# Performance work log

Hardware: AMD Instinct MI355X
Metric: run time of the kernel (lower is better)

Reference implementation:

```python
"""Hybrid streaming-encoder trunk: 2 interleaved post-norm (DeepNorm) residual layers.

Layer i uses token mixer (i mod 2): 0 = Griffin recurrent block (causal depthwise conv + RG-LRU),
1 = RWKV-7 time mixing (data-dependent decay, vector-valued delta-rule state update).
Every layer is followed by a PEER product-key single-neuron expert channel mixer.
Each sub-layer: x <- LayerNorm(alpha * x + f(x)), alpha = (2*DEPTH)^(1/4).
All mixers are strictly causal (forward recurrences, left-padded conv, one-step token shift),
which satisfies the chunk-causal constraint for chunks of CHUNK frames.

Input  x: (BATCH, SEQ, D_MODEL) float32
Output  : (BATCH, SEQ, D_MODEL)
"""
import jax, jax.numpy as jnp
from jax import lax

D_MODEL = 1024
BATCH = 8
SEQ = 2048
DEPTH = 2

N_MIXERS = 2
N_RGLRU_LAYERS = (DEPTH + 1) // 2
N_RWKV_LAYERS = DEPTH // 2

RG_WIDTH = ((4 * D_MODEL // 3 + 127) // 128) * 128
RG_HEADS = 16
RG_BLOCK = RG_WIDTH // RG_HEADS
RG_CONV = 4
RG_C = 8.0

RWKV_HEAD = 64
RWKV_HEADS = D_MODEL // RWKV_HEAD
RWKV_DECAY_LORA = 64
RWKV_AAA_LORA = 64
RWKV_GATE_LORA = 128
RWKV_GN_EPS = 64e-5
RWKV_L2_EPS = 1e-12

PEER_HEADS = 8
PEER_NKEYS = 128
PEER_EXPERTS = PEER_NKEYS * PEER_NKEYS
PEER_DKEY = 256
PEER_DHALF = PEER_DKEY // 2
PEER_TOPK = 16
PEER_BLOCK = 128

DEEPNORM_ALPHA = (2 * DEPTH) ** 0.25
DEEPNORM_BETA = (8 * DEPTH) ** -0.25
LN_EPS = 1e-5


def layer_norm(x, g, b):
    xf = x.astype(jnp.float32)
    mu = jnp.mean(xf, axis=-1, keepdims=True)
    var = jnp.mean(jnp.square(xf - mu), axis=-1, keepdims=True)
    return ((xf - mu) * lax.rsqrt(var + LN_EPS) * g + b).astype(x.dtype)


def causal_depthwise_conv(x, w, b):
    y = lax.conv_general_dilated(
        x, w[:, None, :], window_strides=(1,), padding=[(RG_CONV - 1, 0)],
        dimension_numbers=("NWC", "WIO", "NWC"), feature_group_count=x.shape[-1])
    return y + b


def _linear_recurrence_combine(left, right):
    a_l, b_l = left
    a_r, b_r = right
    return a_l * a_r, a_r * b_l + b_r


def rglru_mixer(x, w_in, conv_w, conv_b, w_a, b_a, w_x, b_x, lam, w_out):
    """Griffin recurrent block. x: (B,S,D) -> (B,S,D)."""
    bsz, s, _ = x.shape
    h = x @ w_in
    gate_branch = jax.nn.gelu(h[..., :RG_WIDTH])
    xc = causal_depthwise_conv(h[..., RG_WIDTH:], conv_w, conv_b)
    xh = xc.reshape(bsz, s, RG_HEADS, RG_BLOCK).astype(jnp.float32)
    r = jax.nn.sigmoid(jnp.einsum("bshi,hij->bshj", xh, w_a.astype(jnp.float32)) + b_a)
    i = jax.nn.sigmoid(jnp.einsum("bshi,hij->bshj", xh, w_x.astype(jnp.float32)) + b_x)
    log_a = -RG_C * jax.nn.softplus(-lam.astype(jnp.float32)) * r
    a = jnp.exp(log_a)
    u = jnp.sqrt(-jnp.expm1(2.0 * log_a)) * (i * xh)
    _, hs = lax.associative_scan(_linear_recurrence_combine, (a, u), axis=1)
    y = (hs.reshape(bsz, s, RG_WIDTH) * gate_branch).astype(x.dtype)
    return y @ w_out


def _rwkv7_step(state, inp):
    r_t, w_t, k_t, v_t, a_t, b_t = inp
    sa = jnp.einsum("bhvk,bhk->bhv", state, a_t)
    state = (state * w_t[:, :, None, :] + sa[..., None] * b_t[:, :, None, :]
             + v_t[..., None] * k_t[:, :, None, :])
    return state, jnp.einsum("bhvk,bhk->bhv", state, r_t)


def rwkv7_time_mix(x, mix, w_r, w_k, w_v, w0, w1, w2, a0, a1, a2, g1, g2,
                   k_k, k_a, r_k, lnx_g, lnx_b, w_o):
    """RWKV-7 time mixing. x: (B,S,D) -> (B,S,D)."""
    bsz, s, d = x.shape
    xx = jnp.pad(x, ((0, 0), (1, 0), (0, 0)))[:, :-1] - x
    xr, xw, xk, xv, xa, xg = (x + xx * mix[m] for m in range(6))
    r = xr @ w_r
    k = xk @ w_k
    v = xv @ w_v
    w_log = -jax.nn.softplus(-(w0 + jnp.tanh(xw @ w1) @ w2)) - 0.5
    a = jax.nn.sigmoid(a0 + (xa @ a1) @ a2)
    g = jax.nn.sigmoid(xg @ g1) @ g2

    def heads(t):
        return t.reshape(bsz, s, RWKV_HEADS, RWKV_HEAD).astype(jnp.float32)

    r, w_log, k, v, a = heads(r), heads(w_log), heads(k), heads(v), heads(a)
    kk = k * k_k.reshape(RWKV_HEADS, RWKV_HEAD).astype(jnp.float32)
    kk = kk / jnp.maximum(jnp.sqrt(jnp.sum(kk * kk, axis=-1, keepdims=True)), RWKV_L2_EPS)
    k = k * (1.0 + (a - 1.0) * k_a.reshape(RWKV_HEADS, RWKV_HEAD).astype(jnp.float32))
    decay = jnp.exp(-jnp.exp(w_log))
    seq = tuple(jnp.moveaxis(t, 1, 0) for t in (r, decay, k, v, -kk, kk * a))
    state0 = jnp.zeros((bsz, RWKV_HEADS, RWKV_HEAD, RWKV_HEAD), jnp.float32)
    _, o = lax.scan(_rwkv7_step, state0, seq)
    o = jnp.moveaxis(o, 0, 1)
    mu = jnp.mean(o, axis=-1, keepdims=True)
    var = jnp.mean(jnp.square(o - mu), axis=-1, keepdims=True)
    o = ((o - mu) * lax.rsqrt(var + RWKV_GN_EPS)).reshape(bsz, s, d) * lnx_g + lnx_b
    bonus = jnp.sum(r * k * r_k.astype(jnp.float32), axis=-1, keepdims=True) * v
    o = o + bonus.reshape(bsz, s, d)
    return (o * g).astype(x.dtype) @ w_o


def peer_channel_mix(x, w_q, sub_keys, u, v):
    """PEER: product-key retrieval of single-neuron experts. x: (B,S,D) -> (B,S,D)."""
    bsz, s, d = x.shape
    n_tok = bsz * s
    n_blk = n_tok // PEER_BLOCK
    xt = x.reshape(n_tok, d)
    q = (xt @ w_q).reshape(n_blk, PEER_BLOCK, PEER_HEADS, 2, PEER_DHALF)
    keys = sub_keys.astype(jnp.float32)

    def block(args):
        xb, qb = args
        sc = jnp.einsum("thpd,hpnd->thpn", qb.astype(jnp.float32), keys)
        sv, si = lax.top_k(sc, PEER_TOPK)
        comb = (sv[:, :, 0, :, None] + sv[:, :, 1, None, :]).reshape(
            PEER_BLOCK, PEER_HEADS, PEER_TOPK * PEER_TOPK)
        cv, ci = lax.top_k(comb, PEER_TOPK)
        i0 = jnp.take_along_axis(si[:, :, 0], ci // PEER_TOPK, axis=-1)
        i1 = jnp.take_along_axis(si[:, :, 1], ci % PEER_TOPK, axis=-1)
        eid = i0 * PEER_NKEYS + i1
        gate = jax.nn.softmax(cv, axis=-1)
        u_sel = u[eid]
        v_sel = v[eid]
        act = jax.nn.gelu(jnp.einsum("td,thkd->thk", xb, u_sel).astype(jnp.float32))
        coef = (gate * act).astype(xb.dtype)
        return jnp.einsum("thk,thkd->td", coef, v_sel)

    y = lax.map(block, (xt.reshape(n_blk, PEER_BLOCK, d), q))
    return y.reshape(bsz, s, d)


def setup_inputs(seed: int = 0) -> dict:
    key = jax.random.key(seed)
    ks = jax.random.split(key, 40)
    f32 = jnp.float32
    D, W, H, Bk = D_MODEL, RG_WIDTH, RG_HEADS, RG_BLOCK
    nA, nB = N_RGLRU_LAYERS, N_RWKV_LAYERS
    nrm = lambda k, shape, scale: jax.random.normal(k, shape, f32) * scale

    x = jax.random.normal(ks[0], (BATCH, SEQ, D), f32)
    rg_w_in = nrm(ks[1], (nA, D, 2 * W), D ** -0.5)
    rg_conv_w = nrm(ks[2], (nA, RG_CONV, W), RG_CONV ** -0.5)
    rg_conv_b = nrm(ks[3], (nA, W), 0.01)
    rg_w_a = nrm(ks[4], (nA, H, Bk, Bk), Bk ** -0.5)
    rg_b_a = nrm(ks[5], (nA, H, Bk), 0.01)
    rg_w_x = nrm(ks[6], (nA, H, Bk, Bk), Bk ** -0.5)
    rg_b_x = nrm(ks[7], (nA, H, Bk), 0.01)
    a_pow = jax.random.uniform(ks[8], (nA, H, Bk), f32, 0.9, 0.999) ** (1.0 / RG_C)
    rg_lambda = jnp.log(a_pow) - jnp.log1p(-a_pow)
    rg_w_out = nrm(ks[9], (nA, W, D), DEEPNORM_BETA * W ** -0.5)
    rw_mix = jax.random.uniform(ks[10], (nB, 6, D), f32)
    rw_w_r = nrm(ks[11], (nB, D, D), D ** -0.5)
    rw_w_k = nrm(ks[12], (nB, D, D), D ** -0.5)
    rw_w_v = nrm(ks[13], (nB, D, D), D ** -0.5)
    rw_w0 = jax.random.uniform(ks[14], (nB, D), f32, -5.0, -0.5)
    rw_w1 = nrm(ks[15], (nB, D, RWKV_DECAY_LORA), D ** -0.5)
    rw_w2 = nrm(ks[16], (nB, RWKV_DECAY_LORA, D), 0.1 * RWKV_DECAY_LORA ** -0.5)
    rw_a0 = nrm(ks[17], (nB, D), 0.1)
    rw_a1 = nrm(ks[18], (nB, D, RWKV_AAA_LORA), D ** -0.5)
    rw_a2 = nrm(ks[19], (nB, RWKV_AAA_LORA, D), 0.5 * RWKV_AAA_LORA ** -0.5)
    rw_g1 = nrm(ks[20], (nB, D, RWKV_GATE_LORA), D ** -0.5)
    rw_g2 = nrm(ks[21], (nB, RWKV_GATE_LORA, D), RWKV_GATE_LORA ** -0.5)
    rw_k_k = 0.85 + nrm(ks[22], (nB, D), 0.05)
    rw_k_a = 1.0 + nrm(ks[23], (nB, D), 0.05)
    rw_r_k = nrm(ks[24], (nB, RWKV_HEADS, RWKV_HEAD), 0.1)
    rw_lnx_g = 1.0 + nrm(ks[25], (nB, D), 0.01)
    rw_lnx_b = nrm(ks[26], (nB, D), 0.01)
    rw_w_o = nrm(ks[27], (nB, D, D), DEEPNORM_BETA * D ** -0.5)
    peer_w_q = nrm(ks[28], (DEPTH, D, PEER_HEADS * PEER_DKEY), D ** -0.5)
    peer_sub_keys = nrm(ks[29], (DEPTH, PEER_HEADS, 2, PEER_NKEYS, PEER_DHALF), PEER_DHALF ** -0.5)
    peer_u = nrm(ks[30], (DEPTH, PEER_EXPERTS, D), D ** -0.5)
    peer_v = nrm(ks[31], (DEPTH, PEER_EXPERTS, D), DEEPNORM_BETA * PEER_HEADS ** -0.5)
    ln_g = 1.0 + nrm(ks[32], (DEPTH, 2, D), 0.01)
    ln_b = nrm(ks[33], (DEPTH, 2, D), 0.01)
    return {
        "x": x,
        "rg_w_in": rg_w_in, "rg_conv_w": rg_conv_w, "rg_conv_b": rg_conv_b,
        "rg_w_a": rg_w_a, "rg_b_a": rg_b_a, "rg_w_x": rg_w_x, "rg_b_x": rg_b_x,
        "rg_lambda": rg_lambda, "rg_w_out": rg_w_out,
        "rw_mix": rw_mix, "rw_w_r": rw_w_r, "rw_w_k": rw_w_k, "rw_w_v": rw_w_v,
        "rw_w0": rw_w0, "rw_w1": rw_w1, "rw_w2": rw_w2,
        "rw_a0": rw_a0, "rw_a1": rw_a1, "rw_a2": rw_a2,
        "rw_g1": rw_g1, "rw_g2": rw_g2, "rw_k_k": rw_k_k, "rw_k_a": rw_k_a,
        "rw_r_k": rw_r_k, "rw_lnx_g": rw_lnx_g, "rw_lnx_b": rw_lnx_b, "rw_w_o": rw_w_o,
        "peer_w_q": peer_w_q, "peer_sub_keys": peer_sub_keys, "peer_u": peer_u, "peer_v": peer_v,
        "ln_g": ln_g, "ln_b": ln_b,
    }


def reference(x, rg_w_in, rg_conv_w, rg_conv_b, rg_w_a, rg_b_a, rg_w_x, rg_b_x, rg_lambda, rg_w_out,
              rw_mix, rw_w_r, rw_w_k, rw_w_v, rw_w0, rw_w1, rw_w2, rw_a0, rw_a1, rw_a2,
              rw_g1, rw_g2, rw_k_k, rw_k_a, rw_r_k, rw_lnx_g, rw_lnx_b, rw_w_o,
              peer_w_q, peer_sub_keys, peer_u, peer_v, ln_g, ln_b):
    for i in range(DEPTH):
        j = i // N_MIXERS
        if i % N_MIXERS == 0:
            m = rglru_mixer(x, rg_w_in[j], rg_conv_w[j], rg_conv_b[j], rg_w_a[j], rg_b_a[j],
                            rg_w_x[j], rg_b_x[j], rg_lambda[j], rg_w_out[j])
        else:
            m = rwkv7_time_mix(x, rw_mix[j], rw_w_r[j], rw_w_k[j], rw_w_v[j], rw_w0[j], rw_w1[j],
                               rw_w2[j], rw_a0[j], rw_a1[j], rw_a2[j], rw_g1[j], rw_g2[j],
                               rw_k_k[j], rw_k_a[j], rw_r_k[j], rw_lnx_g[j], rw_lnx_b[j], rw_w_o[j])
        x = layer_norm(DEEPNORM_ALPHA * x + m, ln_g[i, 0], ln_b[i, 0])
        c = peer_channel_mix(x, peer_w_q[i], peer_sub_keys[i], peer_u[i], peer_v[i])
        x = layer_norm(DEEPNORM_ALPHA * x + c, ln_g[i, 1], ln_b[i, 1])
    return x
```

## Files before the change

kernel.hip:

```cpp
#include <hip/hip_runtime.h>
#include <cstdio>
#include <cstdint>

#define LAS __attribute__((address_space(3)))
#define GAS __attribute__((address_space(1)))
typedef unsigned short bf16_t;
typedef short bf16x8 __attribute__((ext_vector_type(8)));
typedef float f32x4 __attribute__((ext_vector_type(4)));
typedef float f32x2 __attribute__((ext_vector_type(2)));
typedef unsigned u32x4 __attribute__((ext_vector_type(4)));
typedef unsigned u32x2 __attribute__((ext_vector_type(2)));
typedef __bf16 bf16x2_t __attribute__((ext_vector_type(2)));

namespace mk {
constexpr int D = 1024, NB = 8, S = 2048, T = NB * S, W = 1408, NH = 16, HB = 88;
constexpr float ALPHA = 1.41421356237f, LN_EPS = 1e-5f;
constexpr int NWAVES = 8, NTHREADS = 512;

__device__ __forceinline__ unsigned f2bf(float f) { unsigned u = __builtin_bit_cast(unsigned, f); return (u + 0x7fffu + ((u >> 16) & 1u)) >> 16; }
__device__ __forceinline__ unsigned pk2(float lo, float hi) { return f2bf(lo) | (f2bf(hi) << 16); }
__device__ __forceinline__ float bf_lo(unsigned w) { return __builtin_bit_cast(float, w << 16); }
__device__ __forceinline__ float bf_hi(unsigned w) { return __builtin_bit_cast(float, w & 0xffff0000u); }
__device__ __forceinline__ float ldbf(const bf16_t* p) { return __builtin_bit_cast(float, ((unsigned)*p) << 16); }
__device__ __forceinline__ unsigned cvt_pk_bf16(float lo, float hi) { unsigned r; asm volatile("v_cvt_pk_bf16_f32 %0, %1, %2" : "=v"(r) : "v"(lo), "v"(hi)); return r; }
__device__ __forceinline__ unsigned cvt_pk_bf16_c(float lo, float hi) { f32x2 v = {lo, hi}; bf16x2_t b = __builtin_convertvector(v, bf16x2_t); return __builtin_bit_cast(unsigned, b); }
__device__ __forceinline__ float fast_exp(float x) { return __builtin_amdgcn_exp2f(x * 1.44269504089f); }
__device__ __forceinline__ float fast_rcp(float x) { return __builtin_amdgcn_rcpf(x); }
__device__ __forceinline__ float fast_sigmoid(float x) { return fast_rcp(1.f + fast_exp(-x)); }
__device__ __forceinline__ float fast_tanh(float x) { float e = fast_exp(-2.f * fabsf(x)); float t = (1.f - e) * fast_rcp(1.f + e); return x < 0.f ? -t : t; }
__device__ __forceinline__ float gelu_tanh(float x) { const float c = 0.7978845608028654f; float u = c * (x + 0.044715f * x * x * x); return x * fast_sigmoid(2.f * u); }
__device__ __forceinline__ float softplus_f(float x) { return x > 15.f ? x : __logf(1.f + fast_exp(x)); }
__device__ __forceinline__ int lane_id() { return (int)__builtin_amdgcn_mbcnt_hi(~0u, __builtin_amdgcn_mbcnt_lo(~0u, 0u)); }
__device__ __forceinline__ float wave_sum(float v) {
#pragma unroll
    for (int o = 1; o < 64; o <<= 1) v += __shfl_xor(v, o);
    return v;
}
template <int CTRL> __device__ __forceinline__ float dpp_f(float v) { return __builtin_bit_cast(float, __builtin_amdgcn_update_dpp(0, __builtin_bit_cast(int, v), CTRL, 0xf, 0xf, false)); }
#define DPP_QP_1032 0xB1
#define DPP_QP_2301 0x4E
#define DPP_ROW_HALF_MIRROR 0x141
#define DPP_ROW_MIRROR 0x140
#define DPP_ROW_ROR(n) (0x120 + (n))
__device__ __forceinline__ float sum8(float v) { v += dpp_f<DPP_QP_1032>(v); v += dpp_f<DPP_QP_2301>(v); v += dpp_f<DPP_ROW_HALF_MIRROR>(v); return v; }
__device__ __forceinline__ float sum16(float v) { v = sum8(v); v += dpp_f<DPP_ROW_ROR(8)>(v); return v; }

#define XB_TMO      128
#define XB_XCNT(j)  (256  + 64 * (j))
#define XB_XSUB(j)  (1280 + 64 * (j))
#define XB_XGEN(j)  (2304 + 64 * (j))
#define XB_TOP      3328
#define XB_TOPGEN   3392
#define XCD_BAR_WORDS 3456
#define XB_SPIN_CAP (1u << 20)
__device__ __forceinline__ unsigned xb_ld(unsigned* p)              { return __hip_atomic_load(p, __ATOMIC_RELAXED, __HIP_MEMORY_SCOPE_AGENT); }
__device__ __forceinline__ unsigned xb_add(unsigned* p, unsigned v) { return __hip_atomic_fetch_add(p, v, __ATOMIC_RELAXED, __HIP_MEMORY_SCOPE_AGENT); }
__device__ __forceinline__ unsigned xb_xcc_id() { return (unsigned)__builtin_amdgcn_s_getreg((3 << 11) | 20) & 0xFu; }
#define XB_SPIN(cond, bar) do { unsigned _sp = 0; while (cond) { __builtin_amdgcn_s_sleep(1); \
    if ((++_sp & 255u) == 0u) { if (xb_ld(&(bar)[XB_TMO])) break; if (_sp > XB_SPIN_CAP) { atomicAdd(&(bar)[XB_TMO], 1u); break; } } } } while (0)
struct XcdBarrier { unsigned* bar; unsigned x; volatile LAS unsigned* st; };
__device__ __forceinline__ XcdBarrier xcd_barrier_post(unsigned* bar, volatile LAS unsigned* st) {
    XcdBarrier b; b.bar = bar; b.x = xb_xcc_id(); b.st = st;
    if (threadIdx.x == 0) (void)xb_add(&bar[XB_XCNT(b.x)], 1u);
    return b;
}
__device__ __forceinline__ void xcd_barrier_complete(unsigned* bar, unsigned x, unsigned& nloc, unsigned& nx) {
    const unsigned G = gridDim.x * gridDim.y * gridDim.z;
    unsigned sum, cnt, mine, sp = 0u;
    for (;;) {
        sum = 0u; cnt = 0u; mine = 0u;
#pragma unroll
        for (unsigned j = 0; j < 16; ++j) { const unsigned c = xb_ld(&bar[XB_XCNT(j)]); sum += c; cnt += (c > 0u) ? 1u : 0u; mine = (j == x) ? c : mine; }
        if (sum == G) break;
        __builtin_amdgcn_s_sleep(1);
        if ((++sp & 255u) == 0u) { if (xb_ld(&bar[XB_TMO])) break; if (sp > XB_SPIN_CAP) { atomicAdd(&bar[XB_TMO], 1u); break; } }
    }
    nloc = mine > 0u ? mine : 1u; nx = cnt > 0u ? cnt : 1u;
}
__device__ __forceinline__ void xcd_barrier(const XcdBarrier& b, const bool leader) {
    asm volatile("s_waitcnt vmcnt(0)" ::: "memory");
    __syncthreads();
    if (leader) {
        unsigned* bar = b.bar;
        __builtin_amdgcn_s_waitcnt(0);
        unsigned nloc = b.st[0], nx = b.st[1];
        if (nloc == 0u) { xcd_barrier_complete(bar, b.x, nloc, nx); b.st[0] = nloc; b.st[1] = nx; }
        const unsigned old = xb_add(&bar[XB_XSUB(b.x)], 1u);
        const unsigned gen = old / nloc;
        if (old + 1u == (gen + 1u) * nloc) {
            __builtin_amdgcn_fence(__ATOMIC_RELEASE, "agent");
            asm volatile("s_waitcnt vmcnt(0)" ::: "memory");
            const unsigned og = xb_add(&bar[XB_TOP], 1u);
            const unsigned tg = og / nx;
            if (og + 1u == (tg + 1u) * nx) xb_add(&bar[XB_TOPGEN], 1u);
            else XB_SPIN(xb_ld(&bar[XB_TOPGEN]) == tg, bar);
            __builtin_amdgcn_fence(__ATOMIC_ACQUIRE, "agent");
            xb_add(&bar[XB_XGEN(b.x)], 1u);
            asm volatile("s_waitcnt vmcnt(0)" ::: "memory");
        } else {
            XB_SPIN(xb_ld(&bar[XB_XGEN(b.x)]) == gen, bar);
            __builtin_amdgcn_fence(__ATOMIC_ACQUIRE, "agent");
            asm volatile("s_waitcnt vmcnt(0)" ::: "memory");
        }
    }
    __syncthreads();
}

namespace pg8 {
constexpr int BM = 256, BK = 64, HALF = 128, HTB = HALF * BK * 2, STAGE_BYTES = 8 * HTB, NXCD = 8, WGM = 8;
__host__ __device__ __forceinline__ int lds_byte(int r, int c) { const int st = (r >> 4) * 2 + (c >> 5), rr = r & 15, cc = c & 31, ob = rr * 64 + cc * 2; return st * 1024 + (ob ^ (((ob >> 9) & 1) << 5)); }
__host__ __device__ __forceinline__ void stage_rc(int b, int& R, int& C) { const int st = b / 1024, sb = b % 1024, swz = sb ^ (((sb >> 9) & 1) << 5); R = (st >> 1) * 16 + swz / 64; C = (st & 1) * 32 + (swz % 64) / 2; }
__host__ __device__ __forceinline__ int perm32(int rho) { const int n = rho >> 4, i = rho & 15; return 8 * (i >> 2) + 4 * n + (i & 3); }

struct Unit { const char* A; const char* B; int pm, pn; };
template <class P> struct Order {
    int nM, nN, nwg, G, c; P p;
    __device__ __forceinline__ void init(int nM_, int nN_, int G_, int c_, const P& p_) { nM = nM_; nN = nN_; nwg = nM * nN; G = G_; c = c_; p = p_; }
    __device__ __forceinline__ bool next(int i, Unit& u) const {
        const long L = (long)i * G + c; if (L >= nwg) return false;
        int wgid = (int)L; { const int q = nwg / NXCD, r = nwg % NXCD, xcd = wgid % NXCD, off = wgid / NXCD; wgid = (xcd < r ? xcd * (q + 1) : r * (q + 1) + (xcd - r) * q) + off; }
        const int nig = WGM * nN, gid = wgid / nig, fm = gid * WGM, gsz = (nM - fm) < WGM ? (nM - fm) : WGM;
        u.pm = fm + ((wgid % nig) % gsz); u.pn = (wgid % nig) / gsz; p.locate(u); return true;
    }
};

template <class Epi, class Sched, bool ALIGN_EPI, bool SP2>
__device__ __forceinline__ void gemm_phase(LAS unsigned char* lds, const int tid, const int lda, const int ldb, const int K, const Sched& S, const Epi& E) {
    const int wid = __builtin_amdgcn_readfirstlane(tid >> 6), lane = tid & 63, wr = wid >> 2, wc = wid & 3, fr = lane & 15, fq = lane >> 4;
    const int nt = K / BK;
    unsigned voffA[2], voffB[2];
#pragma unroll
    for (int i = 0; i < 2; ++i) { int R, C; stage_rc(tid * 16 + i * 8192, R, C); const int Rb = Epi::PERM ? ((R & ~31) + perm32(R & 31)) : R;
        voffA[i] = (unsigned)(R * lda + C) * 2u; voffB[i] = (unsigned)(Rb * ldb + C) * 2u; }
    const size_t kstep = (size_t)(BK * 2);
    const size_t hstepA = (size_t)HALF * lda * 2, hstepB = (size_t)HALF * ldb * 2;
    const unsigned ldsw = (unsigned)wid * 1024u;
    const int aoff = lds_byte(wr * 64 + fr, fq * 8), boff = lds_byte(wc * 32 + fr, fq * 8);
#define PG8_SA(b, h) (((b) * 2 + (h)) * HTB)
#define PG8_SB(b, h) ((4 + (b) * 2 + (h)) * HTB)
#define PG8_STAGE(bufoff, gbase, voff) do { _Pragma("unroll") for (int _i = 0; _i < 2; ++_i) \
        __builtin_amdgcn_global_load_lds((const unsigned*)((const char*)(gbase) + (voff)[_i]), (LAS unsigned*)(lds + (bufoff) + ldsw + _i * 8192), 16, 0, 0); } while (0)
#define PG8_LDA(dst, b, h) do { _Pragma("unroll") for (int m = 0; m < 4; ++m) _Pragma("unroll") for (int k = 0; k < 2; ++k) dst[m][k] = *(const LAS bf16x8*)(lds + PG8_SA(b, h) + aoff + m * 2048 + k * 1024); } while (0)
#define PG8_LDB(dst, b, h) do { _Pragma("unroll") for (int n = 0; n < 2; ++n) _Pragma("unroll") for (int k = 0; k < 2; ++k) dst[n][k] = *(const LAS bf16x8*)(lds + PG8_SB(b, h) + boff + n * 2048 + k * 1024); } while (0)
#define PG8_MMA(ai, bj, At, Bt) do { __builtin_amdgcn_s_setprio(1); _Pragma("unroll") for (int m = 0; m < 4; ++m) _Pragma("unroll") for (int n = 0; n < 2; ++n) _Pragma("unroll") for (int k = 0; k < 2; ++k) \
        acc[ai][bj][m][n] = __builtin_amdgcn_mfma_f32_16x16x32_bf16(Bt[n][k], At[m][k], acc[ai][bj][m][n], 0, 0, 0); __builtin_amdgcn_s_setprio(0); } while (0)
#define PG8_WAIT_V(n) asm volatile("s_waitcnt vmcnt(" #n ")" ::: "memory")
#define PG8_WAIT_L(n) asm volatile("s_waitcnt lgkmcnt(" #n ")" ::: "memory")
#define PG8_BAR __builtin_amdgcn_s_barrier()
#define PG8_SCHED __builtin_amdgcn_sched_barrier(0)
    Unit cur, nxt; int ui = 0;
    if (!S.next(0, cur)) return;
    f32x4 acc[2][2][4][2];
#pragma unroll
    for (int a = 0; a < 2; ++a)
#pragma unroll
        for (int b = 0; b < 2; ++b)
#pragma unroll
            for (int m = 0; m < 4; ++m)
#pragma unroll
                for (int n = 0; n < 2; ++n) acc[a][b][m][n] = (f32x4){0.f, 0.f, 0.f, 0.f};
    bf16x8 At[4][2], B0[2][2], B1[2][2];
    const char* cA = cur.A; const char* cB = cur.B;
    if constexpr (SP2) {
        PG8_STAGE(PG8_SB(0, 0), cB, voffB); PG8_STAGE(PG8_SB(0, 1), cB + hstepB, voffB); PG8_STAGE(PG8_SA(0, 0), cA, voffA); PG8_STAGE(PG8_SA(0, 1), cA + hstepA, voffA);
        if (wr == 1) PG8_BAR;
        PG8_WAIT_V(2); PG8_BAR;
        PG8_STAGE(PG8_SB(1, 0), cB + kstep, voffB); PG8_STAGE(PG8_SA(1, 0), cA + kstep, voffA); PG8_STAGE(PG8_SB(1, 1), cB + hstepB + kstep, voffB);
        PG8_WAIT_V(6); PG8_BAR;
    } else {
        PG8_STAGE(PG8_SB(0, 0), cB, voffB); PG8_STAGE(PG8_SA(0, 0), cA, voffA); PG8_STAGE(PG8_SB(0, 1), cB + hstepB, voffB); PG8_STAGE(PG8_SA(0, 1), cA + hstepA, voffA);
        if (wr == 1) PG8_BAR;
        PG8_WAIT_V(4); PG8_BAR;
        PG8_STAGE(PG8_SB(1, 0), cB + kstep, voffB); PG8_STAGE(PG8_SA(1, 0), cA + kstep, voffA); PG8_STAGE(PG8_SB(1, 1), cB + hstepB + kstep, voffB);
        PG8_WAIT_V(6); PG8_BAR;
    }
    for (;;) {
        const bool has_next = S.next(ui + 1, nxt);
        const char* nA = has_next ? nxt.A : cA; const char* nB = has_next ? nxt.B : cB;
#pragma unroll 1
        for (int t = 0; t < nt; t += 2) {
            const bool last = (t == nt - 2);
            const char* a1 = cA + (size_t)(t + 1) * kstep;
            const char* a2 = last ? nA : cA + (size_t)(t + 2) * kstep; const char* b2 = last ? nB : cB + (size_t)(t + 2) * kstep;
            const char* a3 = a2 + kstep; const char* b3 = b2 + kstep;
            if constexpr (SP2) {
            PG8_LDB(B0, 0, 0); PG8_LDB(B1, 0, 1); PG8_SCHED; PG8_LDA(At, 0, 0); PG8_STAGE(PG8_SA(1, 1), a1 + hstepA, voffA);
            PG8_WAIT_V(8); PG8_WAIT_L(0); PG8_BAR; PG8_MMA(0, 0, At, B0); PG8_MMA(0, 1, At, B1); PG8_BAR; PG8_SCHED;
            PG8_LDA(At, 0, 1); PG8_STAGE(PG8_SB(0, 0), b2, voffB); PG8_STAGE(PG8_SB(0, 1), b2 + hstepB, voffB); PG8_STAGE(PG8_SA(0, 0), a2, voffA);
            PG8_WAIT_V(8); PG8_WAIT_L(0); PG8_BAR; PG8_MMA(1, 0, At, B0); PG8_MMA(1, 1, At, B1); PG8_BAR; PG8_SCHED;
            PG8_LDB(B0, 1, 0); PG8_LDB(B1, 1, 1); PG8_SCHED; PG8_LDA(At, 1, 0); PG8_STAGE(PG8_SA(0, 1), a2 + hstepA, voffA);
            PG8_WAIT_V(8); PG8_WAIT_L(0); PG8_BAR; PG8_MMA(0, 0, At, B0); PG8_MMA(0, 1, At, B1); PG8_BAR; PG8_SCHED;
            PG8_LDA(At, 1, 1); PG8_STAGE(PG8_SB(1, 0), b3, voffB); PG8_STAGE(PG8_SB(1, 1), b3 + hstepB, voffB); PG8_STAGE(PG8_SA(1, 0), a3, voffA);
            PG8_WAIT_V(8); PG8_WAIT_L(0); PG8_BAR; PG8_MMA(1, 0, At, B0); PG8_MMA(1, 1, At, B1); PG8_BAR; PG8_SCHED;
            } else {
            PG8_LDB(B0, 0, 0); PG8_SCHED; PG8_LDA(At, 0, 0); PG8_STAGE(PG8_SA(1, 1), a1 + hstepA, voffA);
            PG8_WAIT_L(8); PG8_BAR; PG8_WAIT_L(0); PG8_MMA(0, 0, At, B0); PG8_BAR; PG8_SCHED;
            PG8_LDB(B1, 0, 1); PG8_STAGE(PG8_SB(0, 0), b2, voffB);
            PG8_BAR; PG8_WAIT_L(0); PG8_MMA(0, 1, At, B1); PG8_BAR;
            PG8_LDA(At, 0, 1); PG8_STAGE(PG8_SA(0, 0), a2, voffA);
            PG8_BAR; PG8_WAIT_L(0); PG8_MMA(1, 0, At, B0); PG8_BAR; PG8_SCHED;
            PG8_STAGE(PG8_SB(0, 1), b2 + hstepB, voffB);
            PG8_WAIT_V(6); PG8_BAR; PG8_MMA(1, 1, At, B1); PG8_BAR;
            PG8_LDB(B0, 1, 0); PG8_SCHED; PG8_LDA(At, 1, 0); PG8_STAGE(PG8_SA(0, 1), a2 + hstepA, voffA);
            PG8_WAIT_L(8); PG8_BAR; PG8_WAIT_L(0); PG8_MMA(0, 0, At, B0); PG8_BAR; PG8_SCHED;
            PG8_LDB(B1, 1, 1); PG8_STAGE(PG8_SB(1, 0), b3, voffB);
            PG8_BAR; PG8_WAIT_L(0); PG8_MMA(0, 1, At, B1); PG8_BAR;
            PG8_LDA(At, 1, 1); PG8_STAGE(PG8_SA(1, 0), a3, voffA);
            PG8_BAR; PG8_WAIT_L(0); PG8_MMA(1, 0, At, B0); PG8_BAR; PG8_SCHED;
            PG8_STAGE(PG8_SB(1, 1), b3 + hstepB, voffB);
            PG8_WAIT_V(6); PG8_BAR; PG8_MMA(1, 1, At, B1); PG8_BAR;
            }
        }
        if constexpr (ALIGN_EPI) { if (wr == 0) PG8_BAR; }
        { int l_e = lane_id(); asm volatile("" : "+v"(l_e)); E(acc, cur, wr, wc, l_e & 15, l_e >> 4); }
        if (!has_next) break;
#pragma unroll
        for (int a = 0; a < 2; ++a)
#pragma unroll
            for (int b = 0; b < 2; ++b)
#pragma unroll
                for (int m = 0; m < 4; ++m)
#pragma unroll
                    for (int n = 0; n < 2; ++n) acc[a][b][m][n] = (f32x4){0.f, 0.f, 0.f, 0.f};
        cur = nxt; cA = nA; cB = nB; ++ui;
        if constexpr (ALIGN_EPI) { if (wr == 1) PG8_BAR; }
    }
    PG8_WAIT_V(0);
    if constexpr (!ALIGN_EPI) { if (wr == 0) PG8_BAR; }
    PG8_BAR;
#undef PG8_SA
#undef PG8_SB
#undef PG8_STAGE
#undef PG8_LDA
#undef PG8_LDB
#undef PG8_MMA
#undef PG8_WAIT_V
#undef PG8_WAIT_L
#undef PG8_BAR
#undef PG8_SCHED
}
}
}
namespace mk {
constexpr size_t MiB = 1u << 20;
constexpr size_t WS_CTL = 0, CTL_ZERO_BYTES = 65536;
constexpr size_t WS_WIN = 1 * MiB, WS_WG = 7 * MiB, WS_WOUT = 10 * MiB, WS_WPEER = 13 * MiB, WS_WRKV = 21 * MiB, WS_WL2 = 29 * MiB, WS_WO = 31 * MiB, WS_VEC = 33 * MiB;
constexpr size_t WS_UB = 34 * MiB, WS_VB = 66 * MiB;
constexpr size_t WS_X0B = 98 * MiB, WS_GATE = 130 * MiB, WS_H2 = 174 * MiB, WS_XC = 218 * MiB, WS_A = 262 * MiB, WS_U = 350 * MiB, WS_AGG = 438 * MiB;
constexpr size_t WS_Y = WS_H2, WS_Z0 = WS_A, WS_XF = 350 * MiB, WS_XB0 = 98 * MiB;
constexpr size_t WS_SC0 = 130 * MiB, WS_EID0 = 258 * MiB, WS_GW0 = 266 * MiB;
constexpr size_t WS_MIX = 34 * MiB, WS_R = 226 * MiB, WS_K = 258 * MiB, WS_V = 290 * MiB, WS_LORA = 322 * MiB, WS_WDEC = 98 * MiB, WS_AA = 162 * MiB, WS_G = 194 * MiB, WS_OG = WS_R;
constexpr size_t WS_Z1 = 98 * MiB, WS_XB1 = 162 * MiB;
constexpr size_t WS_SC1 = 194 * MiB, WS_EID1 = 322 * MiB, WS_GW1 = 330 * MiB;
constexpr size_t WS_PART0 = 130 * MiB, WS_ZP0 = 194 * MiB, WS_PART1 = 194 * MiB, WS_ZP1 = 258 * MiB;
constexpr size_t WS_DBG = 444 * MiB, WS_END = 512 * MiB;
constexpr int CW_BAR = 4096;
constexpr int LDS_BYTES = 163840, MISC_OFF = LDS_BYTES - 256;

struct Args { const float* in[34]; float* out; unsigned char* ws; int ph_lo, ph_hi; };

struct Frame {
    LAS unsigned char* lds; volatile LAS unsigned* MISC; unsigned* ctl; unsigned char* ws;
    int tid, lane, wave, vcu, G, gw, NGW, bx;
    float* out;
};
#define LDS_WAIT() asm volatile("s_waitcnt lgkmcnt(0)" ::: "memory")

__device__ __forceinline__ void transpose_item(const float* W, int K, int N, bf16_t* WT, int ldt, int row_off, int col_off, LAS float* scr, int item, int lane) {
    const int nblk = N / 32, kb = item / nblk, nb = item % nblk, k0 = 64 * kb, n0 = 32 * nb;
#pragma unroll 8
    for (int i = 0; i < 32; ++i) { const int kk = 2 * i + (lane >> 5); scr[kk * 33 + (lane & 31)] = W[(size_t)(k0 + kk) * N + n0 + (lane & 31)]; }
    LDS_WAIT(); asm volatile("" ::: "memory");
    const int c = lane & 7;
#pragma unroll
    for (int j = 0; j < 4; ++j) { const int n = (lane >> 3) + 8 * j; const LAS float* s = scr + (8 * c) * 33 + n;
        u32x4 o; o.x = pk2(s[0 * 33], s[1 * 33]); o.y = pk2(s[2 * 33], s[3 * 33]); o.z = pk2(s[4 * 33], s[5 * 33]); o.w = pk2(s[6 * 33], s[7 * 33]);
        *(u32x4*)(WT + (size_t)(row_off + n0 + n) * ldt + col_off + k0 + 8 * c) = o; }
    LDS_WAIT(); asm volatile("" ::: "memory");
    (void)K;
}
__device__ __forceinline__ int gates_koff(int q) { int s = 128 * (q > 0 ? q - 1 : 0); return s > 1024 ? 1024 : s; }

__device__ __forceinline__ void cvt_stream(const float* src, bf16_t* dst, size_t n8, size_t w, size_t nw) {
    for (size_t i = w; i < n8; i += nw) { const f32x4 a = *(const f32x4*)(src + i * 8), b = *(const f32x4*)(src + i * 8 + 4);
        u32x4 o; o.x = pk2(a.x, a.y); o.y = pk2(a.z, a.w); o.z = pk2(b.x, b.y); o.w = pk2(b.z, b.w); *(u32x4*)(dst + i * 8) = o; }
}

__device__ __forceinline__ void cvt_stream_fp8(const float* src, unsigned char* dst, size_t n16, size_t w, size_t nw, float scale) {
    for (size_t i = w; i < n16; i += nw) { const f32x4 a = *(const f32x4*)(src + i * 16) * scale, b = *(const f32x4*)(src + i * 16 + 4) * scale, c = *(const f32x4*)(src + i * 16 + 8) * scale, d = *(const f32x4*)(src + i * 16 + 12) * scale;
        u32x4 o; int t;
        t = __builtin_amdgcn_cvt_pk_fp8_f32(a.x, a.y, 0, false); o.x = (unsigned)__builtin_amdgcn_cvt_pk_fp8_f32(a.z, a.w, t, true);
        t = __builtin_amdgcn_cvt_pk_fp8_f32(b.x, b.y, 0, false); o.y = (unsigned)__builtin_amdgcn_cvt_pk_fp8_f32(b.z, b.w, t, true);
        t = __builtin_amdgcn_cvt_pk_fp8_f32(c.x, c.y, 0, false); o.z = (unsigned)__builtin_amdgcn_cvt_pk_fp8_f32(c.z, c.w, t, true);
        t = __builtin_amdgcn_cvt_pk_fp8_f32(d.x, d.y, 0, false); o.w = (unsigned)__builtin_amdgcn_cvt_pk_fp8_f32(d.z, d.w, t, true);
        *(u32x4*)(dst + ((i & 63) >> 3) * ((size_t)16384 * 128) + (i >> 6) * 128 + (i & 7) * 16) = o; }
}
constexpr float U_SCALE = 256.f, V_SCALE = 32.f;

__device__ __forceinline__ void p0_prologue(Frame& F, const Args& args) {
    LAS float* scr = (LAS float*)(F.lds + F.wave * 16384);
    const int gw = F.gw, NGW = F.NGW, lane = F.lane;
    bf16_t* Win_t = (bf16_t*)(F.ws + WS_WIN); bf16_t* Wout_t = (bf16_t*)(F.ws + WS_WOUT); bf16_t* Wrkv_t = (bf16_t*)(F.ws + WS_WRKV); bf16_t* Wl2_t = (bf16_t*)(F.ws + WS_WL2); bf16_t* Wo_t = (bf16_t*)(F.ws + WS_WO);
    for (int it = gw; it < 16 * 88; it += NGW) transpose_item(args.in[1], 1024, 2816, Win_t, 1024, 0, 0, scr, it, lane);
    for (int it = gw; it < 22 * 32; it += NGW) transpose_item(args.in[9], 1408, 1024, Wout_t, 1408, 0, 0, scr, it, lane);
    for (int it = gw; it < 512; it += NGW) transpose_item(args.in[11], 1024, 1024, Wrkv_t, 1024, 0, 0, scr, it, lane);
    for (int it = gw; it < 512; it += NGW) transpose_item(args.in[12], 1024, 1024, Wrkv_t, 1024, 1024, 0, scr, it, lane);
    for (int it = gw; it < 512; it += NGW) transpose_item(args.in[13], 1024, 1024, Wrkv_t, 1024, 2048, 0, scr, it, lane);
    for (int it = gw; it < 32; it += NGW) transpose_item(args.in[15], 1024, 64, Wrkv_t, 1024, 3072, 0, scr, it, lane);
    for (int it = gw; it < 32; it += NGW) transpose_item(args.in[18], 1024, 64, Wrkv_t, 1024, 3328, 0, scr, it, lane);
    for (int it = gw; it < 64; it += NGW) transpose_item(args.in[20], 1024, 128, Wrkv_t, 1024, 3584, 0, scr, it, lane);
    for (int it = gw; it < 512; it += NGW) transpose_item(args.in[27], 1024, 1024, Wo_t, 1024, 0, 0, scr, it, lane);
    for (int it = gw; it < 32; it += NGW) transpose_item(args.in[16], 64, 1024, Wl2_t, 256, 0, 0, scr, it, lane);
    for (int it = gw; it < 32; it += NGW) transpose_item(args.in[19], 64, 1024, Wl2_t, 256, 1024, 64, scr, it, lane);
    for (int it = gw; it < 64; it += NGW) transpose_item(args.in[21], 128, 1024, Wl2_t, 256, 2048, 128, scr, it, lane);
    const size_t gt = (size_t)gw * 64 + lane, NGT = (size_t)NGW * 64;
    const u32x4 z4 = {0u, 0u, 0u, 0u};
    for (size_t i = gt; i < (size_t)768 * 128; i += NGT) {
        const int row = 3072 + (int)(i / 128), r = row - 3072; const bool data = (r < 64) || (r >= 256 && r < 320) || (r >= 512 && r < 640);
        if (!data) *(u32x4*)(Wrkv_t + (size_t)row * 1024 + (i % 128) * 8) = z4; }
    for (size_t i = gt; i < (size_t)3072 * 32; i += NGT) {
        const int row = (int)(i / 32), c8 = (int)(i % 32) * 8, g = row >> 10; const int lo = g == 0 ? 0 : (g == 1 ? 64 : 128), hi = g == 0 ? 64 : (g == 1 ? 128 : 256);
        if (c8 < lo || c8 >= hi) *(u32x4*)(Wl2_t + (size_t)row * 256 + c8) = z4; }
    { bf16_t* Wg_t = (bf16_t*)(F.ws + WS_WG);
      for (size_t i = gt; i < (size_t)2816 * 48; i += NGT) {
          const int row = (int)(i / 48), k8 = (int)(i % 48) * 8, q = row >> 8, r = row & 255, gs = r >> 7, ch = 128 * q + (r & 127), h = ch / HB, j = ch % HB;
          const float* w = (gs ? args.in[6] : args.in[4]) + (size_t)h * HB * HB; const int kg0 = gates_koff(q) + k8;
          float v[8];
#pragma unroll
          for (int e = 0; e < 8; ++e) { const int kg = kg0 + e; v[e] = (kg / HB == h) ? w[(kg % HB) * HB + j] : 0.f; }
          u32x4 o; o.x = pk2(v[0], v[1]); o.y = pk2(v[2], v[3]); o.z = pk2(v[4], v[5]); o.w = pk2(v[6], v[7]);
          *(u32x4*)(Wg_t + (size_t)row * 384 + k8) = o; } }
    for (int it = gw; it < 4096; it += NGW) {
        const int layer = it >> 11, hp = (it >> 7) & 15, n0 = ((it >> 4) & 7) * 16, k0 = (it & 15) * 64;
        const float* keys = args.in[29] + ((size_t)layer * 16 + hp) * 128 * 128; const float* wq = args.in[28] + (size_t)layer * 1024 * 2048 + hp * 128;
        bf16_t* We = (bf16_t*)(F.ws + WS_WPEER) + (size_t)layer * 2048 * 1024;
        f32x4 acc[4];
#pragma unroll
        for (int s = 0; s < 4; ++s) acc[s] = (f32x4){0.f, 0.f, 0.f, 0.f};
        const int li = lane & 15, q = lane >> 4;
        for (int dc = 0; dc < 8; ++dc) {
            const int d = 16 * dc + 4 * q;
            const f32x4 a = *(const f32x4*)(keys + (size_t)(n0 + li) * 128 + d);
            f32x4 b[4];
#pragma unroll
            for (int s = 0; s < 4; ++s) b[s] = *(const f32x4*)(wq + (size_t)(k0 + 16 * s + li) * 2048 + d);
#pragma unroll
            for (int e = 0; e < 4; ++e)
#pragma unroll
                for (int s = 0; s < 4; ++s) acc[s] = __builtin_amdgcn_mfma_f32_16x16x4f32(a[e], b[s][e], acc[s], 0, 0, 0);
        }
#pragma unroll
        for (int s = 0; s < 4; ++s)
#pragma unroll
            for (int r = 0; r < 4; ++r) We[(size_t)(hp * 128 + n0 + 4 * q + r) * 1024 + k0 + 16 * s + li] = (bf16_t)f2bf(acc[s][r]);
    }
    cvt_stream(args.in[0], (bf16_t*)(F.ws + WS_X0B), (size_t)T * D / 8, gt, NGT);
    cvt_stream_fp8(args.in[30], F.ws + WS_UB, (size_t)16384 * D / 16, gt, NGT, U_SCALE);
    cvt_stream_fp8(args.in[31], F.ws + WS_VB, (size_t)16384 * D / 16, gt, NGT, V_SCALE);
    { float* sl = (float*)(F.ws + WS_VEC); for (size_t i = gt; i < (size_t)W; i += NGT) { const float l = args.in[8][i]; sl[i] = -8.f * (l < -15.f ? -l : log1pf(expf(-l))); } }
}

struct ProbPlain { const char* A; const char* B; size_t strideA, strideB;
    __device__ __forceinline__ void locate(pg8::Unit& u) const { u.A = A + (size_t)u.pm * strideA; u.B = B + (size_t)u.pn * strideB; } };
struct ProbGates { const char* A; const char* B;
    __device__ __forceinline__ void locate(pg8::Unit& u) const { u.A = A + (size_t)u.pm * (256 * W * 2) + gates_koff(u.pn) * 2; u.B = B + (size_t)u.pn * (256 * 384 * 2); } };
struct ProbRkv { const char* mix; const char* B;
    __device__ __forceinline__ void locate(pg8::Unit& u) const { const int pn = u.pn; const int j = pn < 4 ? 0 : (pn < 8 ? 2 : (pn < 12 ? 3 : (pn == 12 ? 1 : (pn == 13 ? 4 : 5))));
        u.A = mix + (size_t)j * ((size_t)T * D * 2) + (size_t)u.pm * (256 * D * 2); u.B = B + (size_t)pn * (256 * D * 2); } };

struct EpiWin { static constexpr bool PERM = true; bf16_t* gate; bf16_t* h2;
    __device__ __forceinline__ void operator()(const f32x4 (&acc)[2][2][4][2], const pg8::Unit& u, int wr, int wc, int fr, int fq) const {
        const int row0 = u.pm * 256 + wr * 64 + fr;
#pragma unroll
        for (int bj = 0; bj < 2; ++bj) { const int hb = 2 * u.pn + bj; const bool isg = hb < 11; bf16_t* base = isg ? gate : h2; const int col = 128 * (isg ? hb : hb - 11) + wc * 32 + 8 * fq;
#pragma unroll
            for (int ai = 0; ai < 2; ++ai)
#pragma unroll
                for (int m = 0; m < 4; ++m) { f32x4 v0 = acc[ai][bj][m][0], v1 = acc[ai][bj][m][1];
                    if (isg) {
#pragma unroll
                        for (int j = 0; j < 4; ++j) { v0[j] = gelu_tanh(v0[j]); v1[j] = gelu_tanh(v1[j]); } }
                    u32x4 w; w.x = cvt_pk_bf16(v0[0], v0[1]); w.y = cvt_pk_bf16(v0[2], v0[3]); w.z = cvt_pk_bf16(v1[0], v1[1]); w.w = cvt_pk_bf16(v1[2], v1[3]);
                    *(u32x4*)(base + (size_t)(row0 + ai * 128 + m * 16) * W + col) = w; } }
    } };
struct EpiGates { static constexpr bool PERM = false; const bf16_t* xc; const float* sl; const float* ba; const float* bx; float* a; float* uo;
    __device__ __forceinline__ void operator()(const f32x4 (&acc)[2][2][4][2], const pg8::Unit& u, int wr, int wc, int fr, int fq) const {
        const int row0 = u.pm * 256 + wr * 64 + fr;
#pragma unroll
        for (int ai = 0; ai < 2; ++ai)
#pragma unroll
            for (int m = 0; m < 4; ++m) {
#pragma unroll
                for (int n = 0; n < 2; ++n) { const int c = 128 * u.pn + wc * 32 + 16 * n + 4 * fq; const size_t off = (size_t)(row0 + ai * 128 + m * 16) * W + c;
                    const f32x4 s4 = *(const f32x4*)(sl + c), ba4 = *(const f32x4*)(ba + c), bx4 = *(const f32x4*)(bx + c);
                    const u32x2 xw = *(const u32x2*)(xc + off);
                    const f32x4 pa = acc[ai][0][m][n] + ba4, px = acc[ai][1][m][n] + bx4; f32x4 av, uv; const f32x4 xs = {bf_lo(xw.x), bf_hi(xw.x), bf_lo(xw.y), bf_hi(xw.y)};
#pragma unroll
                    for (int j = 0; j < 4; ++j) { const float r = fast_sigmoid(pa[j]), ig = fast_sigmoid(px[j]); const float la = s4[j] * r; const float aa = fast_exp(la);
                        av[j] = aa; uv[j] = sqrtf(fmaxf(1.f - aa * aa, 0.f)) * ig * xs[j]; }
                    *(f32x4*)(a + off) = av; *(f32x4*)(uo + off) = uv; __builtin_amdgcn_sched_barrier(0); }
                asm volatile("" ::: "memory"); }
    } };
struct EpiRes { static constexpr bool PERM = false; const float* res; float* z;
    __device__ __forceinline__ void operator()(const f32x4 (&acc)[2][2][4][2], const pg8::Unit& u, int wr, int wc, int fr, int fq) const {
        const int row0 = u.pm * 256 + wr * 64 + fr, col0 = u.pn * 256 + wc * 32 + 4 * fq;
#pragma unroll
        for (int ai = 0; ai < 2; ++ai)
#pragma unroll
            for (int m = 0; m < 4; ++m) { const size_t off = (size_t)(row0 + ai * 128 + m * 16) * D + col0;
#pragma unroll
                for (int bj = 0; bj < 2; ++bj)
#pragma unroll
                    for (int n = 0; n < 2; ++n) { const f32x4 r4 = *(const f32x4*)(res + off + bj * 128 + n * 16); *(f32x4*)(z + off + bj * 128 + n * 16) = r4 * ALPHA + acc[ai][bj][m][n]; } }
    } };
struct EpiScores { static constexpr bool PERM = false; float* sc;
    __device__ __forceinline__ void operator()(const f32x4 (&acc)[2][2][4][2], const pg8::Unit& u, int wr, int wc, int fr, int fq) const {
#pragma unroll
        for (int ai = 0; ai < 2; ++ai) { const int tb = 4 * u.pm + 2 * ai + wr;
#pragma unroll
            for (int bj = 0; bj < 2; ++bj) { const int hp = 2 * u.pn + bj; float* base = sc + ((size_t)(tb * 16 + hp) * 128) * 64;
#pragma unroll
                for (int m = 0; m < 4; ++m) { const int tl = 16 * m + fr;
#pragma unroll
                    for (int n = 0; n < 2; ++n) { const int nn = 32 * wc + 16 * n + 4 * fq;
#pragma unroll
                        for (int j = 0; j < 4; ++j) base[(size_t)(nn + j) * 64 + tl] = acc[ai][bj][m][n][j]; } } } }
    } };
struct EpiRkv { static constexpr bool PERM = true; bf16_t* r; bf16_t* lora;
    __device__ __forceinline__ void operator()(const f32x4 (&acc)[2][2][4][2], const pg8::Unit& u, int wr, int wc, int fr, int fq) const {
        const int row0 = u.pm * 256 + wr * 64 + fr, pn = u.pn;
        if (pn < 12) { bf16_t* base = r + (size_t)(pn >> 2) * ((size_t)T * D); const int col0 = (pn & 3) * 256 + wc * 32 + 8 * fq;
#pragma unroll
            for (int ai = 0; ai < 2; ++ai)
#pragma unroll
                for (int m = 0; m < 4; ++m)
#pragma unroll
                    for (int bj = 0; bj < 2; ++bj) { const f32x4 v0 = acc[ai][bj][m][0], v1 = acc[ai][bj][m][1];
                        u32x4 w; w.x = cvt_pk_bf16(v0[0], v0[1]); w.y = cvt_pk_bf16(v0[2], v0[3]); w.z = cvt_pk_bf16(v1[0], v1[1]); w.w = cvt_pk_bf16(v1[2], v1[3]);
                        *(u32x4*)(base + (size_t)(row0 + ai * 128 + m * 16) * D + col0 + bj * 128) = w; }
        } else {
            const int kind = pn - 12;
            const int lim = kind == 2 ? 128 : 64, dst0 = kind == 0 ? 0 : (kind == 1 ? 64 : 128);
#pragma unroll
            for (int bj = 0; bj < 2; ++bj) { const int cl = 128 * bj + wc * 32 + 8 * fq; if (cl < lim) {
#pragma unroll
                for (int ai = 0; ai < 2; ++ai)
#pragma unroll
                    for (int m = 0; m < 4; ++m) { f32x4 v0 = acc[ai][bj][m][0], v1 = acc[ai][bj][m][1];
#pragma unroll
                        for (int j = 0; j < 4; ++j) { if (kind == 0) { v0[j] = fast_tanh(v0[j]); v1[j] = fast_tanh(v1[j]); } else if (kind == 2) { v0[j] = fast_sigmoid(v0[j]); v1[j] = fast_sigmoid(v1[j]); } }
                        u32x4 w; w.x = cvt_pk_bf16(v0[0], v0[1]); w.y = cvt_pk_bf16(v0[2], v0[3]); w.z = cvt_pk_bf16(v1[0], v1[1]); w.w = cvt_pk_bf16(v1[2], v1[3]);
                        *(u32x4*)(lora + (size_t)(row0 + ai * 128 + m * 16) * 256 + dst0 + cl) = w; } } }
        }
    } };
struct EpiLora2 { static constexpr bool PERM = true; float* wdec; bf16_t* aa; const float* w0; const float* a0;
    __device__ __forceinline__ void operator()(const f32x4 (&acc)[2][2][4][2], const pg8::Unit& u, int wr, int wc, int fr, int fq) const {
        const int row0 = u.pm * 256 + wr * 64 + fr, pn = u.pn, kind = pn >> 2;
#pragma unroll
        for (int bj = 0; bj < 2; ++bj) { const int col = (pn & 3) * 256 + 128 * bj + wc * 32 + 8 * fq;
            f32x4 c0 = {0.f, 0.f, 0.f, 0.f}, c1 = c0;
            if (kind == 0) { c0 = *(const f32x4*)(w0 + col); c1 = *(const f32x4*)(w0 + col + 4); } else if (kind == 1) { c0 = *(const f32x4*)(a0 + col); c1 = *(const f32x4*)(a0 + col + 4); }
#pragma unroll
            for (int ai = 0; ai < 2; ++ai)
#pragma unroll
                for (int m = 0; m < 4; ++m) { f32x4 v0 = acc[ai][bj][m][0] + c0, v1 = acc[ai][bj][m][1] + c1; const size_t off = (size_t)(row0 + ai * 128 + m * 16) * D + col;
                    if (kind == 0) {
#pragma unroll
                        for (int j = 0; j < 4; ++j) { v0[j] = fast_exp(-0.60653066f * fast_sigmoid(v0[j])); v1[j] = fast_exp(-0.60653066f * fast_sigmoid(v1[j])); }
                        *(f32x4*)(wdec + off) = v0; *(f32x4*)(wdec + off + 4) = v1;
                    } else {
                        if (kind == 1) {
#pragma unroll
                            for (int j = 0; j < 4; ++j) { v0[j] = fast_sigmoid(v0[j]); v1[j] = fast_sigmoid(v1[j]); } }
                        u32x4 w; w.x = cvt_pk_bf16(v0[0], v0[1]); w.y = cvt_pk_bf16(v0[2], v0[3]); w.z = cvt_pk_bf16(v1[0], v1[1]); w.w = cvt_pk_bf16(v1[2], v1[3]);
                        *(u32x4*)(aa + (size_t)(kind - 1) * ((size_t)T * D) + off) = w; }
                    __builtin_amdgcn_sched_barrier(0); } }
    } };

template <class Epi, class Prob>
__device__ __forceinline__ void run_gemm(Frame& F, int nM, int nN, int lda, int ldb, int K, const Prob& P, const Epi& E) {
    pg8::Order<Prob> S; S.init(nM, nN, F.G, F.bx, P);
    pg8::gemm_phase<Epi, pg8::Order<Prob>, true, true>(F.lds, F.tid, lda, ldb, K, S, E);
}

__device__ __forceinline__ void conv_phase(Frame& F, const float* cw, const float* cb) {
    const bf16_t* h2 = (const bf16_t*)(F.ws + WS_H2); bf16_t* xc = (bf16_t*)(F.ws + WS_XC);
    const size_t gt = (size_t)F.gw * 64 + F.lane, NGT = (size_t)F.NGW * 64;
    for (size_t i = gt; i < (size_t)T * (W / 8); i += NGT) {
        const int t = (int)(i / (W / 8)), c = (int)(i % (W / 8)) * 8, s = t & (S - 1);
        float acc[8];
        { const f32x4 b0 = *(const f32x4*)(cb + c), b1 = *(const f32x4*)(cb + c + 4); acc[0] = b0.x; acc[1] = b0.y; acc[2] = b0.z; acc[3] = b0.w; acc[4] = b1.x; acc[5] = b1.y; acc[6] = b1.z; acc[7] = b1.w; }
#pragma unroll
        for (int j = 0; j < 4; ++j) { if (s - 3 + j >= 0) {
            const u32x4 hv = *(const u32x4*)(h2 + (size_t)(t - 3 + j) * W + c); const f32x4 w0 = *(const f32x4*)(cw + j * W + c), w1 = *(const f32x4*)(cw + j * W + c + 4);
            acc[0] += w0.x * bf_lo(hv.x); acc[1] += w0.y * bf_hi(hv.x); acc[2] += w0.z * bf_lo(hv.y); acc[3] += w0.w * bf_hi(hv.y);
            acc[4] += w1.x * bf_lo(hv.z); acc[5] += w1.y * bf_hi(hv.z); acc[6] += w1.z * bf_lo(hv.w); acc[7] += w1.w * bf_hi(hv.w); } }
        u32x4 o; o.x = pk2(acc[0], acc[1]); o.y = pk2(acc[2], acc[3]); o.z = pk2(acc[4], acc[5]); o.w = pk2(acc[6], acc[7]);
        *(u32x4*)(xc + (size_t)t * W + c) = o;
    }
}
constexpr int RG_CH = 32, RG_NCH = S / RG_CH;
__device__ __forceinline__ void rgscan1_phase(Frame& F) {
    const float* a = (const float*)(F.ws + WS_A); const float* u = (const float*)(F.ws + WS_U); float* agg = (float*)(F.ws + WS_AGG);
    for (int it = F.gw; it < NB * RG_NCH * 11; it += F.NGW) {
        const int cg = it % 11, ch = (it / 11) % RG_NCH, b = it / (11 * RG_NCH), c = cg * 128 + 2 * F.lane; const size_t t0 = (size_t)b * S + (size_t)ch * RG_CH;
        f32x2 P = {1.f, 1.f}, H = {0.f, 0.f};
#pragma unroll 8
        for (int s = 0; s < RG_CH; ++s) { const f32x2 av = *(const f32x2*)(a + (t0 + s) * W + c), uv = *(const f32x2*)(u + (t0 + s) * W + c); H = av * H + uv; P = P * av; }
        const size_t o = (size_t)(b * RG_NCH + ch) * W + c; *(f32x2*)(agg + o) = P; *(f32x2*)(agg + o + (size_t)NB * RG_NCH * W) = H;
    }
}
__device__ __forceinline__ void rgscan2_phase(Frame& F) {
    const float* a = (const float*)(F.ws + WS_A); const float* u = (const float*)(F.ws + WS_U); const float* agg = (const float*)(F.ws + WS_AGG);
    const bf16_t* gate = (const bf16_t*)(F.ws + WS_GATE); bf16_t* y = (bf16_t*)(F.ws + WS_Y);
    for (int it = F.gw; it < NB * RG_NCH * 11; it += F.NGW) {
        const int cg = it % 11, ch = (it / 11) % RG_NCH, b = it / (11 * RG_NCH), c = cg * 128 + 2 * F.lane; const size_t t0 = (size_t)b * S + (size_t)ch * RG_CH;
        f32x2 H = {0.f, 0.f};
        for (int j = 0; j < ch; ++j) { const size_t o = (size_t)(b * RG_NCH + j) * W + c; const f32x2 Pj = *(const f32x2*)(agg + o), Hj = *(const f32x2*)(agg + o + (size_t)NB * RG_NCH * W); H = Pj * H + Hj; }
#pragma unroll 8
        for (int s = 0; s < RG_CH; ++s) { const size_t o = (t0 + s) * W + c; const f32x2 av = *(const f32x2*)(a + o), uv = *(const f32x2*)(u + o); H = av * H + uv;
            const unsigned gw_ = *(const unsigned*)(gate + o); *(unsigned*)(y + o) = pk2(H.x * bf_lo(gw_), H.y * bf_hi(gw_)); }
    }
}
__device__ __forceinline__ void ln_phase(Frame& F, const float* z, const float* g, const float* bb, float* xf, bf16_t* xb) {
    for (int m = F.gw; m < T; m += F.NGW) {
        const f32x4* zr = (const f32x4*)(z + (size_t)m * D) + F.lane; f32x4 v[4]; float s = 0.f;
#pragma unroll
        for (int j = 0; j < 4; ++j) { v[j] = zr[64 * j]; s += (v[j].x + v[j].y) + (v[j].z + v[j].w); }
        const float mean = wave_sum(s) * (1.f / D); float s2 = 0.f;
#pragma unroll
        for (int j = 0; j < 4; ++j) { v[j] = v[j] - mean; s2 += (v[j].x * v[j].x + v[j].y * v[j].y) + (v[j].z * v[j].z + v[j].w * v[j].w); }
        const float rstd = 1.f / sqrtf(wave_sum(s2) * (1.f / D) + LN_EPS);
#pragma unroll
        for (int j = 0; j < 4; ++j) { const int c = 4 * F.lane + 256 * j; const f32x4 o = v[j] * rstd * *(const f32x4*)(g + c) + *(const f32x4*)(bb + c);
            *(f32x4*)(xf + (size_t)m * D + c) = o; if (xb) { u32x2 w; w.x = pk2(o.x, o.y); w.y = pk2(o.z, o.w); *(u32x2*)(xb + (size_t)m * D + c) = w; } }
    }
}
__device__ __forceinline__ void ins16(float (&s)[16], float x) {
#pragma unroll
    for (int i = 0; i < 16; ++i) { const float hi = fmaxf(s[i], x); x = fminf(s[i], x); s[i] = hi; }
}
__device__ __forceinline__ void topk_phase(Frame& F, const float* sc, int* eid, float* gwt) {
    for (int it = F.gw; it < (T / 64) * 8; it += F.NGW) {
        const int tb = it >> 3, h = it & 7, t = tb * 64 + F.lane;
        float s0[16], s1[16];
#pragma unroll
        for (int i = 0; i < 16; ++i) { s0[i] = -__builtin_inff(); s1[i] = -__builtin_inff(); }
        const float* p0 = sc + ((size_t)(tb * 16 + 2 * h) * 128) * 64 + F.lane; const float* p1 = p0 + 128 * 64;
#pragma unroll 4
        for (int n = 0; n < 128; ++n) { const float v = p0[(size_t)n * 64]; ins16(s0, __builtin_bit_cast(float, (__builtin_bit_cast(unsigned, v) & ~127u) | (unsigned)(127 - n))); }
#pragma unroll 4
        for (int n = 0; n < 128; ++n) { const float v = p1[(size_t)n * 64]; ins16(s1, __builtin_bit_cast(float, (__builtin_bit_cast(unsigned, v) & ~127u) | (unsigned)(127 - n))); }
        float tt[16];
#pragma unroll
        for (int i = 0; i < 16; ++i) tt[i] = -__builtin_inff();
#pragma unroll
        for (int i = 0; i < 16; ++i)
#pragma unroll
            for (int j = 0; j < 16; ++j) if ((i + 1) * (j + 1) <= 16) { const float c = s0[i] + s1[j]; ins16(tt, __builtin_bit_cast(float, (__builtin_bit_cast(unsigned, c) & ~255u) | (unsigned)(255 - (i * 16 + j)))); }
        float e[16], sum = 0.f;
#pragma unroll
        for (int r = 0; r < 16; ++r) { e[r] = fast_exp(tt[r] - tt[0]); sum += e[r]; }
        const float inv = 1.f / sum;
        int ids[16];
#pragma unroll
        for (int r = 0; r < 16; ++r) { const unsigned code = 255u - (__builtin_bit_cast(unsigned, tt[r]) & 255u); const unsigned ci = code >> 4, cj = code & 15u; unsigned i0 = 0, i1 = 0;
#pragma unroll
            for (int i = 0; i < 16; ++i) { i0 = (ci == (unsigned)i) ? (127u - (__builtin_bit_cast(unsigned, s0[i]) & 127u)) : i0; i1 = (cj == (unsigned)i) ? (127u - (__builtin_bit_cast(unsigned, s1[i]) & 127u)) : i1; }
            ids[r] = (int)(i0 * 128u + i1); }
        int* ep = eid + (size_t)t * 128 + h * 16; float* gp = gwt + (size_t)t * 128 + h * 16;
#pragma unroll
        for (int r = 0; r < 16; r += 4) { *(int4*)(ep + r) = make_int4(ids[r], ids[r + 1], ids[r + 2], ids[r + 3]); *(f32x4*)(gp + r) = (f32x4){e[r] * inv, e[r + 1] * inv, e[r + 2] * inv, e[r + 3] * inv}; }
    }
}
__device__ __forceinline__ f32x2 fp8lo(unsigned w) { return __builtin_amdgcn_cvt_pk_f32_fp8((int)w, false); }
__device__ __forceinline__ f32x2 fp8hi(unsigned w) { return __builtin_amdgcn_cvt_pk_f32_fp8((int)w, true); }
__device__ __forceinline__ float gu_dot(const u32x4& r, const f32x2 (&xs)[8]) { f32x2 d = fp8lo(r.x) * xs[0]; d += fp8hi(r.x) * xs[1]; d += fp8lo(r.y) * xs[2]; d += fp8hi(r.y) * xs[3];
    d += fp8lo(r.z) * xs[4]; d += fp8hi(r.z) * xs[5]; d += fp8lo(r.w) * xs[6]; d += fp8hi(r.w) * xs[7]; return sum8(d.x + d.y); }
__device__ __forceinline__ void gu_phase(Frame& F, const float* xf, const int* eid, float* part) {
    const int j = F.bx & 7, sg = F.bx >> 3, lane = F.lane, e8 = lane >> 3, dch = lane & 7;
    const unsigned char* Ub = F.ws + WS_UB + (size_t)j * ((size_t)16384 * 128); float* pj = part + (size_t)j * T * 128; const unsigned lo16 = 16u * dch;
    constexpr int TPW = T / (32 * NWAVES); const int tb = sg * (T / 32) + F.wave * TPW;
    int e0 = eid[(size_t)tb * 128 + lane], e1 = eid[(size_t)tb * 128 + 64 + lane];
    f32x4 xq[4];
#pragma unroll
    for (int q = 0; q < 4; ++q) xq[q] = *(const f32x4*)(xf + (size_t)tb * D + 128 * j + 16 * dch + 4 * q);
#pragma unroll 1
    for (int it = 0; it < TPW; ++it) { const int t = tb + it;
        u32x4 ra[16];
#pragma unroll
        for (int i = 0; i < 16; ++i) { const int ia = __shfl(i < 8 ? e0 : e1, (8 * i + e8) & 63); ra[i] = *(const u32x4*)(Ub + ((unsigned)ia * 128u + lo16)); }
        f32x2 xs[8];
#pragma unroll
        for (int q = 0; q < 4; ++q) { const f32x4 x0 = xq[q] * (1.f / U_SCALE); xs[2 * q] = (f32x2){x0.x, x0.y}; xs[2 * q + 1] = (f32x2){x0.z, x0.w}; }
        const int tn = (it + 1 < TPW) ? t + 1 : t;
        e0 = eid[(size_t)tn * 128 + lane]; e1 = eid[(size_t)tn * 128 + 64 + lane];
#pragma unroll
        for (int q = 0; q < 4; ++q) xq[q] = *(const f32x4*)(xf + (size_t)tn * D + 128 * j + 16 * dch + 4 * q);
        float a0 = 0.f, a1 = 0.f;
#pragma unroll
        for (int i = 0; i < 16; ++i) { const float sa = gu_dot(ra[i], xs); if ((i & 7) == dch) { if (i < 8) a0 = sa; else a1 = sa; } }
        pj[(size_t)t * 128 + 8 * dch + e8] = a0; pj[(size_t)t * 128 + 64 + 8 * dch + e8] = a1;
    }
}
__device__ __forceinline__ void gr_phase(Frame& F, const float* part, float* gwt) {
    const size_t gt = (size_t)F.gw * 64 + F.lane, NGT = (size_t)F.NGW * 64;
    for (size_t i = gt; i < (size_t)T * 32; i += NGT) { f32x4 a = *(const f32x4*)(part + 4 * i);
#pragma unroll
        for (int jj = 1; jj < 8; ++jj) a += *(const f32x4*)(part + (size_t)jj * T * 128 + 4 * i);
        f32x4 g = *(const f32x4*)(gwt + 4 * i);
        g.x *= gelu_tanh(a.x) * (1.f / V_SCALE); g.y *= gelu_tanh(a.y) * (1.f / V_SCALE); g.z *= gelu_tanh(a.z) * (1.f / V_SCALE); g.w *= gelu_tanh(a.w) * (1.f / V_SCALE);
        *(f32x4*)(gwt + 4 * i) = g; }
}
__device__ __forceinline__ void gv_acc(f32x2 (&acc)[8], const u32x4& r, const float c) { const f32x2 c2 = {c, c};
    acc[0] += c2 * fp8lo(r.x); acc[1] += c2 * fp8hi(r.x); acc[2] += c2 * fp8lo(r.y); acc[3] += c2 * fp8hi(r.y); acc[4] += c2 * fp8lo(r.z); acc[5] += c2 * fp8hi(r.z); acc[6] += c2 * fp8lo(r.w); acc[7] += c2 * fp8hi(r.w); }
__device__ __forceinline__ void gv_phase(Frame& F, const float* xf, const int* eid, const float* coef, float* z) {
    const int j = F.bx & 7, sg = F.bx >> 3, lane = F.lane, e8 = lane >> 3, dch = lane & 7;
    const unsigned char* Vb = F.ws + WS_VB + (size_t)j * ((size_t)16384 * 128); const unsigned lo16 = 16u * dch;
    const bool b3 = lane & 8, b4 = lane & 16, b5 = lane & 32;
    const int dd = 128 * j + 16 * dch + 2 * ((b3 ? 4 : 0) + (b4 ? 2 : 0) + (b5 ? 1 : 0));
    constexpr int TPW = T / (32 * NWAVES); const int tb = sg * (T / 32) + F.wave * TPW;
    int e0 = eid[(size_t)tb * 128 + lane], e1 = eid[(size_t)tb * 128 + 64 + lane]; float c0 = coef[(size_t)tb * 128 + lane], c1 = coef[(size_t)tb * 128 + 64 + lane];
    f32x2 xr = *(const f32x2*)(xf + (size_t)tb * D + dd);
#pragma unroll 1
    for (int it = 0; it < TPW; ++it) { const int t = tb + it;
        u32x4 ra[16]; float cf[16];
#pragma unroll
        for (int i = 0; i < 16; ++i) { const int ia = __shfl(i < 8 ? e0 : e1, (8 * i + e8) & 63); ra[i] = *(const u32x4*)(Vb + ((unsigned)ia * 128u + lo16)); cf[i] = __shfl(i < 8 ? c0 : c1, (8 * i + e8) & 63); }
        const f32x2 xcur = xr; const int tn = (it + 1 < TPW) ? t + 1 : t;
        e0 = eid[(size_t)tn * 128 + lane]; e1 = eid[(size_t)tn * 128 + 64 + lane]; c0 = coef[(size_t)tn * 128 + lane]; c1 = coef[(size_t)tn * 128 + 64 + lane];
        xr = *(const f32x2*)(xf + (size_t)tn * D + dd);
        f32x2 acc[8];
#pragma unroll
        for (int m = 0; m < 8; ++m) acc[m] = (f32x2){0.f, 0.f};
#pragma unroll
        for (int i = 0; i < 16; ++i) gv_acc(acc, ra[i], cf[i]);
        f32x2 q[4], p[2], v;
#pragma unroll
        for (int i = 0; i < 4; ++i) { const f32x2 keep = b3 ? acc[4 + i] : acc[i], send = b3 ? acc[i] : acc[4 + i]; q[i] = keep + (f32x2){dpp_f<DPP_ROW_ROR(8)>(send.x), dpp_f<DPP_ROW_ROR(8)>(send.y)}; }
#pragma unroll
        for (int i = 0; i < 2; ++i) { const f32x2 keep = b4 ? q[2 + i] : q[i], send = b4 ? q[i] : q[2 + i]; p[i] = keep + (f32x2){__shfl_xor(send.x, 16), __shfl_xor(send.y, 16)}; }
        { const f32x2 keep = b5 ? p[1] : p[0], send = b5 ? p[0] : p[1]; v = keep + (f32x2){__shfl_xor(send.x, 32), __shfl_xor(send.y, 32)}; }
        *(f32x2*)(z + (size_t)t * D + dd) = xcur * ALPHA + v;
    }
}
__device__ __forceinline__ void mix_phase(Frame& F, const float* mix) {
    const float* xf = (const float*)(F.ws + WS_XF); bf16_t* mx = (bf16_t*)(F.ws + WS_MIX);
    const size_t gt = (size_t)F.gw * 64 + F.lane, NGT = (size_t)F.NGW * 64;
    for (size_t i = gt; i < (size_t)T * (D / 8); i += NGT) {
        const int t = (int)(i >> 7), c = (int)(i & 127) * 8, s = t & (S - 1);
        const f32x4 x0 = *(const f32x4*)(xf + (size_t)t * D + c), x1 = *(const f32x4*)(xf + (size_t)t * D + c + 4);
        f32x4 p0 = {0.f, 0.f, 0.f, 0.f}, p1 = p0;
        if (s > 0) { p0 = *(const f32x4*)(xf + (size_t)(t - 1) * D + c); p1 = *(const f32x4*)(xf + (size_t)(t - 1) * D + c + 4); }
        const f32x4 d0 = p0 - x0, d1 = p1 - x1;
#pragma unroll
        for (int m = 0; m < 6; ++m) { const f32x4 m0 = *(const f32x4*)(mix + m * D + c), m1 = *(const f32x4*)(mix + m * D + c + 4); const f32x4 o0 = x0 + d0 * m0, o1 = x1 + d1 * m1;
            u32x4 o; o.x = pk2(o0.x, o0.y); o.y = pk2(o0.z, o0.w); o.z = pk2(o1.x, o1.y); o.w = pk2(o1.z, o1.w);
            *(u32x4*)(mx + (size_t)m * ((size_t)T * D) + (size_t)t * D + c) = o; }
    }
}
typedef float f32x16 __attribute__((ext_vector_type(16)));
constexpr int RWL = 32, RW_NCH = S / RWL;
constexpr int PK_A2 = 0, PK_RT = 4096, PK_MBR = 8192, PK_BH = 10240, PK_N2 = 14336, PK_MKR = 16384, PK_KH = 18432, PK_VT = 22528, PK_GL = 26624, PK_BON = 26880, PK_BYTES = 27648;
constexpr size_t PK_BATCH = (size_t)1024 * PK_BYTES;
__device__ __forceinline__ unsigned char* pack_ptr(unsigned char* ws, float* out, int b, int hc) {
    unsigned char* base = b < 2 ? ws + 34 * MiB + (size_t)b * PK_BATCH : (b == 2 ? ws + 322 * MiB : (b < 6 ? ws + 414 * MiB + (size_t)(b - 3) * PK_BATCH : (unsigned char*)out + (size_t)(b - 6) * PK_BATCH));
    return base + (size_t)hc * PK_BYTES;
}
__device__ __forceinline__ bf16x8 frag_acc(const f32x16& x, const int s) {
    u32x4 w; w.x = cvt_pk_bf16_c(x[8 * s + 0], x[8 * s + 1]); w.y = cvt_pk_bf16_c(x[8 * s + 2], x[8 * s + 3]); w.z = cvt_pk_bf16_c(x[8 * s + 4], x[8 * s + 5]); w.w = cvt_pk_bf16_c(x[8 * s + 6], x[8 * s + 7]);
    return __builtin_bit_cast(bf16x8, w);
}
__device__ __forceinline__ f32x16 mfma32(bf16x8 a, bf16x8 b, f32x16 c) { return __builtin_amdgcn_mfma_f32_32x32x16_bf16(a, b, c, 0, 0, 0); }
__device__ __forceinline__ float wave_sum_fast(float v) { v = sum16(v); v += __shfl_xor(v, 16); v += __shfl_xor(v, 32); return v; }
#define F16ZERO (f32x16){0.f,0.f,0.f,0.f,0.f,0.f,0.f,0.f,0.f,0.f,0.f,0.f,0.f,0.f,0.f,0.f}

__device__ __forceinline__ void rwprep_phase(Frame& F, const Args& args, const int nbatch) {
    const int lane0 = F.lane;
    LAS unsigned char* wl = F.lds + F.wave * 18432;
    const bf16_t* R = (const bf16_t*)(F.ws + WS_R); const bf16_t* Kt_ = (const bf16_t*)(F.ws + WS_K); const bf16_t* Vt_ = (const bf16_t*)(F.ws + WS_V);
    const bf16_t* AA = (const bf16_t*)(F.ws + WS_AA); const float* WD = (const float*)(F.ws + WS_WDEC);
    for (int it = F.gw; it < nbatch * NH * RW_NCH; it += F.NGW) {
        int lane = lane0; asm volatile("" : "+v"(lane));
        const int r = lane & 31, hh = lane >> 5;
        const int b = it / (NH * RW_NCH), hc = it % (NH * RW_NCH), h = hc / RW_NCH, c = hc % RW_NCH, ch = h * 64 + lane;
        unsigned char* pk = pack_ptr(F.ws, F.out, b, hc);
        const float kkc = args.in[22][ch], kac = args.in[23][ch], rkc = args.in[24][ch];
        const size_t tok0 = (size_t)b * S + (size_t)c * RWL;
        const int posj = 16 * (lane >> 4) + ((lane & 3) | ((lane & 4) << 1) | ((lane & 8) >> 1));
        float gam = 1.f, bon = 0.f;
#pragma unroll 1
        for (int blk = 0; blk < 2; ++blk) {
            unsigned short rr[16], kr[16], ar[16]; float wv[16];
#pragma unroll
            for (int q = 0; q < 16; ++q) { const size_t off = (tok0 + 16 * blk + q) * D + ch; rr[q] = R[off]; kr[q] = Kt_[off]; ar[q] = AA[off]; wv[q] = WD[off]; }
#pragma unroll
            for (int q = 0; q < 16; ++q) { const int t = 16 * blk + q;
                const float rv = __builtin_bit_cast(float, (unsigned)rr[q] << 16), kv = __builtin_bit_cast(float, (unsigned)kr[q] << 16), al = __builtin_bit_cast(float, (unsigned)ar[q] << 16), w = wv[q];
                const float kkr = kv * kkc; const float ss = wave_sum_fast(kkr * kkr); const float kk = kkr / fmaxf(sqrtf(ss), 1e-12f);
                const float km = kv * (1.f + (al - 1.f) * kac);
                const float bs = wave_sum_fast(rv * km * rkc); bon = (lane == t) ? bs : bon;
                const float at = gam * (-kk); gam *= w; const float inv = 1.f / gam;
                const float bt = kk * al * inv, ktv = km * inv, rt = gam * rv;
                *(LAS bf16_t*)(wl + 0 + t * 144 + lane * 2) = (bf16_t)f2bf(at); *(LAS bf16_t*)(wl + 4608 + t * 144 + lane * 2) = (bf16_t)f2bf(bt);
                *(LAS bf16_t*)(wl + 9216 + t * 144 + lane * 2) = (bf16_t)f2bf(ktv); *(LAS bf16_t*)(wl + 13824 + t * 144 + lane * 2) = (bf16_t)f2bf(rt);
                *(bf16_t*)(pk + PK_RT + t * 128 + posj * 2) = (bf16_t)f2bf(rt);
            }
        }
        const float gamL = gam;
        *(float*)(pk + PK_GL + lane * 4) = gamL; if (lane < 32) *(float*)(pk + PK_BON + lane * 4) = bon;
#pragma unroll
        for (int m = 0; m < 4; ++m) { unsigned short e[8];
#pragma unroll
            for (int q = 0; q < 8; ++q) e[q] = Vt_[(tok0 + 8 * m + q) * D + ch];
            u32x4 o; o.x = e[0] | ((unsigned)e[1] << 16); o.y = e[2] | ((unsigned)e[3] << 16); o.z = e[4] | ((unsigned)e[5] << 16); o.w = e[6] | ((unsigned)e[7] << 16);
            *(u32x4*)(pk + PK_VT + lane * 64 + m * 16) = o; }
        LDS_WAIT(); asm volatile("" ::: "memory");
        bf16x8 idf[2];
#pragma unroll
        for (int s = 0; s < 2; ++s) { unsigned e[8];
#pragma unroll
            for (int j = 0; j < 8; ++j) e[j] = (r == 16 * s + 8 * hh + j) ? 0x3F80u : 0u;
            u32x4 w; w.x = e[0] | (e[1] << 16); w.y = e[2] | (e[3] << 16); w.z = e[4] | (e[5] << 16); w.w = e[6] | (e[7] << 16); idf[s] = __builtin_bit_cast(bf16x8, w); }
        bf16x8 xaf[2][2];
#pragma unroll
        for (int kt = 0; kt < 2; ++kt) {
            const int fo = r * 144 + (2 * kt) * 32 + hh * 16;
            f32x16 xb = F16ZERO, xk = F16ZERO, xa = F16ZERO;
            xb = mfma32(*(const LAS bf16x8*)(wl + 4608 + fo), idf[0], xb); xb = mfma32(*(const LAS bf16x8*)(wl + 4608 + fo + 32), idf[1], xb);
            xk = mfma32(*(const LAS bf16x8*)(wl + 9216 + fo), idf[0], xk); xk = mfma32(*(const LAS bf16x8*)(wl + 9216 + fo + 32), idf[1], xk);
            xa = mfma32(*(const LAS bf16x8*)(wl + 0 + fo), idf[0], xa); xa = mfma32(*(const LAS bf16x8*)(wl + 0 + fo + 32), idf[1], xa);
            xaf[kt][0] = frag_acc(xa, 0); xaf[kt][1] = frag_acc(xa, 1);
            const float gl = __shfl(gamL, 32 * kt + r);
#pragma unroll
            for (int g = 0; g < 4; ++g) {
                u32x2 w1; w1.x = pk2(xb[4 * g] * gl, xb[4 * g + 1] * gl); w1.y = pk2(xb[4 * g + 2] * gl, xb[4 * g + 3] * gl);
                *(u32x2*)(pk + PK_BH + (32 * kt + r) * 64 + 2 * (16 * (g >> 1) + 8 * hh + 4 * (g & 1))) = w1;
                u32x2 w2; w2.x = pk2(xk[4 * g] * gl, xk[4 * g + 1] * gl); w2.y = pk2(xk[4 * g + 2] * gl, xk[4 * g + 3] * gl);
                *(u32x2*)(pk + PK_KH + (32 * kt + r) * 64 + 2 * (8 * g + 4 * hh)) = w2; }
        }
        f32x16 pBA = F16ZERO, pBR = F16ZERO, pKR = F16ZERO, qAK = F16ZERO;
#pragma unroll
        for (int ks = 0; ks < 4; ++ks) {
            const int fo = r * 144 + ks * 32 + hh * 16;
            const bf16x8 fA = *(const LAS bf16x8*)(wl + 0 + fo), fB = *(const LAS bf16x8*)(wl + 4608 + fo), fK = *(const LAS bf16x8*)(wl + 9216 + fo), fR = *(const LAS bf16x8*)(wl + 13824 + fo);
            pBA = mfma32(fB, fA, pBA);
            pBR = mfma32(fB, fR, pBR);
            pKR = mfma32(fK, fR, pKR);
            qAK = mfma32(fA, fK, qAK);
        }
        LDS_WAIT(); asm volatile("" ::: "memory");
#pragma unroll
        for (int g = 0; g < 4; ++g) {
            float mb[4], mkv[4];
#pragma unroll
            for (int d = 0; d < 4; ++d) { const int reg = 4 * g + d, row = d + 8 * g + 4 * hh;
                *(LAS float*)(wl + 13824 + row * 144 + r * 4) = (row < r) ? pBA[reg] : 0.f;
                mb[d] = (row <= r) ? pBR[reg] : 0.f; mkv[d] = (row <= r) ? pKR[reg] : 0.f;
                qAK[reg] = (r < row) ? qAK[reg] : 0.f; }
            u32x2 w1; w1.x = pk2(mb[0], mb[1]); w1.y = pk2(mb[2], mb[3]); *(u32x2*)(pk + PK_MBR + r * 64 + 2 * (16 * (g >> 1) + 8 * hh + 4 * (g & 1))) = w1;
            u32x2 w2; w2.x = pk2(mkv[0], mkv[1]); w2.y = pk2(mkv[2], mkv[3]); *(u32x2*)(pk + PK_MKR + r * 64 + 2 * (8 * g + 4 * hh)) = w2;
        }
        *(LAS bf16x8*)(wl + lane * 96) = frag_acc(qAK, 0); *(LAS bf16x8*)(wl + lane * 96 + 16) = frag_acc(qAK, 1);
        *(LAS bf16x8*)(wl + lane * 96 + 32) = xaf[0][0]; *(LAS bf16x8*)(wl + lane * 96 + 48) = xaf[0][1]; *(LAS bf16x8*)(wl + lane * 96 + 64) = xaf[1][0]; *(LAS bf16x8*)(wl + lane * 96 + 80) = xaf[1][1];
        LDS_WAIT(); asm volatile("" ::: "memory");
        float tt[32]; int lmo = 13824;
#pragma unroll
        for (int cc = 31; cc >= 0; --cc) { float acc = (r == cc) ? 1.f : 0.f;
            if (cc < 31 && (cc & 1)) asm volatile("" : "+v"(lmo) : "v"(tt[cc + 1]));
#pragma unroll
            for (int q4 = 0; q4 < 8; ++q4) { if (4 * q4 + 3 > cc) { const f32x4 lm = *(const LAS f32x4*)(wl + lmo + cc * 144 + q4 * 16);
#pragma unroll
                for (int d = 0; d < 4; ++d) { const int i = 4 * q4 + d; if (i > cc) acc += tt[i] * lm[d]; } } }
            tt[cc] = acc; }
        f32x16 a2t0 = F16ZERO, a2t1 = F16ZERO, n2t = F16ZERO;
#pragma unroll
        for (int s = 0; s < 2; ++s) {
            float p[8];
#pragma unroll
            for (int j = 0; j < 8; ++j) p[j] = hh ? tt[16 * s + 8 * (j >> 2) + 4 + (j & 3)] : tt[16 * s + 8 * (j >> 2) + (j & 3)];
            u32x4 wp; wp.x = pk2(p[0], p[1]); wp.y = pk2(p[2], p[3]); wp.z = pk2(p[4], p[5]); wp.w = pk2(p[6], p[7]);
            const bf16x8 fTp = __builtin_bit_cast(bf16x8, wp);
            a2t0 = mfma32(*(const LAS bf16x8*)(wl + lane * 96 + 32 + 16 * s), fTp, a2t0); a2t1 = mfma32(*(const LAS bf16x8*)(wl + lane * 96 + 64 + 16 * s), fTp, a2t1);
            n2t = mfma32(*(const LAS bf16x8*)(wl + lane * 96 + 16 * s), fTp, n2t);
        }
#pragma unroll
        for (int g = 0; g < 4; ++g) {
            u32x2 w0; w0.x = pk2(a2t0[4 * g], a2t0[4 * g + 1]); w0.y = pk2(a2t0[4 * g + 2], a2t0[4 * g + 3]);
            u32x2 w1; w1.x = pk2(a2t1[4 * g], a2t1[4 * g + 1]); w1.y = pk2(a2t1[4 * g + 2], a2t1[4 * g + 3]);
            *(u32x2*)(pk + PK_A2 + r * 128 + 2 * (16 * (0 + (g >> 1)) + 8 * hh + 4 * (g & 1))) = w0;
            *(u32x2*)(pk + PK_A2 + r * 128 + 2 * (16 * (2 + (g >> 1)) + 8 * hh + 4 * (g & 1))) = w1;
            u32x2 w2; w2.x = pk2(n2t[4 * g], n2t[4 * g + 1]); w2.y = pk2(n2t[4 * g + 2], n2t[4 * g + 3]);
            *(u32x2*)(pk + PK_N2 + r * 64 + 2 * (8 * g + 4 * hh)) = w2;
        }
        LDS_WAIT(); asm volatile("" ::: "memory");
    }
}

constexpr int SC_OBUF = 4 * PK_BYTES, SC_BON = SC_OBUF + 2 * 8192;
__device__ __forceinline__ void rwscan2_phase(Frame& F, const Args& args, bf16_t* OG, const int nbatch) {
    const int bx = F.bx; if (bx >= nbatch * NH) return;
    const int b = bx >> 4, h = bx & 15, lane = F.lane, r = lane & 31, hh = lane >> 5, wave = F.wave;
    const bf16_t* Vt_ = (const bf16_t*)(F.ws + WS_V); const bf16_t* G = (const bf16_t*)(F.ws + WS_G);
    const unsigned char* pk0 = pack_ptr(F.ws, F.out, b, h * RW_NCH);
    LAS unsigned char* lds = F.lds;
    const int dp0 = wave == 6 ? 0 : 14, dpn = wave == 6 ? 14 : 13;
#define SC_DMA(chunk) do { const unsigned char* src_ = pk0 + (size_t)(chunk) * PK_BYTES + lane * 16; LAS unsigned char* dst_ = lds + ((chunk) & 3) * PK_BYTES; \
        _Pragma("unroll") for (int p_ = 0; p_ < 14; ++p_) if (p_ < dpn) __builtin_amdgcn_global_load_lds((const unsigned*)(src_ + (dp0 + p_) * 1024), (LAS unsigned*)(dst_ + (dp0 + p_) * 1024), 16, 0, 0); } while (0)
#define SC_WAIT(k) do { if (wave == 6) { if ((k) == 2) asm volatile("s_waitcnt vmcnt(28)" ::: "memory"); else if ((k) == 1) asm volatile("s_waitcnt vmcnt(14)" ::: "memory"); else asm volatile("s_waitcnt vmcnt(0)" ::: "memory"); } \
        else { if ((k) == 2) asm volatile("s_waitcnt vmcnt(26)" ::: "memory"); else if ((k) == 1) asm volatile("s_waitcnt vmcnt(13)" ::: "memory"); else asm volatile("s_waitcnt vmcnt(0)" ::: "memory"); } } while (0)
    f32x16 Z0 = F16ZERO, Z1 = F16ZERO;
    if (wave >= 6) { SC_DMA(0); SC_DMA(1); SC_DMA(2); SC_WAIT(2); }
    asm volatile("" ::: "memory"); __builtin_amdgcn_s_barrier(); asm volatile("" ::: "memory");
    for (int c = 0; c <= RW_NCH; ++c) {
        if (wave >= 6) {
            if (c + 3 < RW_NCH) { SC_DMA(c + 3); SC_WAIT(2); } else if (c + 2 < RW_NCH) { SC_WAIT(1); } else { SC_WAIT(0); }
        } else if (wave < 2) {
            if (c < RW_NCH) {
                const LAS unsigned char* sl = lds + (c & 3) * PK_BYTES; const int vh = wave;
                const bf16x8 zb0 = frag_acc(Z0, 0), zb1 = frag_acc(Z0, 1), zb2 = frag_acc(Z1, 0), zb3 = frag_acc(Z1, 1);
                const bf16x8 vt0 = *(const LAS bf16x8*)(sl + PK_VT + (32 * vh + r) * 64 + hh * 16), vt1 = *(const LAS bf16x8*)(sl + PK_VT + (32 * vh + r) * 64 + 32 + hh * 16);
                f32x16 U = F16ZERO, O = F16ZERO;
                { const LAS unsigned char* pa = sl + PK_A2 + r * 128 + hh * 16; const LAS unsigned char* pr = sl + PK_RT + r * 128 + hh * 16;
                  U = mfma32(*(const LAS bf16x8*)(pa), zb0, U); U = mfma32(*(const LAS bf16x8*)(pa + 32), zb1, U); U = mfma32(*(const LAS bf16x8*)(pa + 64), zb2, U); U = mfma32(*(const LAS bf16x8*)(pa + 96), zb3, U);
                  const LAS unsigned char* pn = sl + PK_N2 + r * 64 + hh * 16; U = mfma32(*(const LAS bf16x8*)(pn), vt0, U); U = mfma32(*(const LAS bf16x8*)(pn + 32), vt1, U);
                  O = mfma32(*(const LAS bf16x8*)(pr), zb0, O); O = mfma32(*(const LAS bf16x8*)(pr + 32), zb1, O); O = mfma32(*(const LAS bf16x8*)(pr + 64), zb2, O); O = mfma32(*(const LAS bf16x8*)(pr + 96), zb3, O);
                  const LAS unsigned char* pm = sl + PK_MKR + r * 64 + hh * 16; O = mfma32(*(const LAS bf16x8*)(pm), vt0, O); O = mfma32(*(const LAS bf16x8*)(pm + 32), vt1, O); }
                const bf16x8 ub0 = frag_acc(U, 0), ub1 = frag_acc(U, 1);
                { const LAS unsigned char* pb = sl + PK_MBR + r * 64 + hh * 16; O = mfma32(*(const LAS bf16x8*)(pb), ub0, O); O = mfma32(*(const LAS bf16x8*)(pb + 32), ub1, O); }
#pragma unroll
                for (int g = 0; g < 4; ++g) { const f32x4 g0 = *(const LAS f32x4*)(sl + PK_GL + 4 * (8 * g + 4 * hh)), g1 = *(const LAS f32x4*)(sl + PK_GL + 4 * (32 + 8 * g + 4 * hh));
#pragma unroll
                    for (int d = 0; d < 4; ++d) { Z0[4 * g + d] *= g0[d]; Z1[4 * g + d] *= g1[d]; } }
                { const LAS unsigned char* pb = sl + PK_BH + r * 64 + hh * 16; const LAS unsigned char* pkk = sl + PK_KH + r * 64 + hh * 16;
                  Z0 = mfma32(*(const LAS bf16x8*)(pb), ub0, Z0); Z0 = mfma32(*(const LAS bf16x8*)(pb + 32), ub1, Z0); Z0 = mfma32(*(const LAS bf16x8*)(pkk), vt0, Z0); Z0 = mfma32(*(const LAS bf16x8*)(pkk + 32), vt1, Z0);
                  Z1 = mfma32(*(const LAS bf16x8*)(pb + 2048), ub0, Z1); Z1 = mfma32(*(const LAS bf16x8*)(pb + 2048 + 32), ub1, Z1); Z1 = mfma32(*(const LAS bf16x8*)(pkk + 2048), vt0, Z1); Z1 = mfma32(*(const LAS bf16x8*)(pkk + 2048 + 32), vt1, Z1); }
                LAS float* ob = (LAS float*)(lds + SC_OBUF + (c & 1) * 8192);
#pragma unroll
                for (int reg = 0; reg < 16; ++reg) ob[((reg & 3) + 8 * (reg >> 2) + 4 * hh) * 64 + 32 * vh + r] = O[reg];
                if (vh == 0 && lane < 32) ((LAS float*)(lds + SC_BON))[(c & 1) * 32 + lane] = *(const LAS float*)(sl + PK_BON + lane * 4);
            }
        } else if (c >= 1) {
            const LAS float* ob = (const LAS float*)(lds + SC_OBUF + ((c - 1) & 1) * 8192); const LAS float* bn = (const LAS float*)(lds + SC_BON) + ((c - 1) & 1) * 32;
            for (int u = (wave - 2) * 64 + lane; u < 512; u += 256) {
                const int t = u >> 4, q = u & 15, c4 = h * 64 + 4 * q; const size_t off = ((size_t)b * S + (size_t)(c - 1) * RWL + t) * D + c4;
                const f32x4 o4 = *(const LAS f32x4*)(ob + t * 64 + 4 * q); const float bs = bn[t];
                const u32x2 vw = *(const u32x2*)(Vt_ + off), gw_ = *(const u32x2*)(G + off); const f32x4 lg4 = *(const f32x4*)(args.in[25] + c4), lb4 = *(const f32x4*)(args.in[26] + c4);
                float sm = (o4.x + o4.y) + (o4.z + o4.w); sm = sum16(sm); const float mu = sm * (1.f / 64.f); const f32x4 dd = o4 - mu;
                float vs = (dd.x * dd.x + dd.y * dd.y) + (dd.z * dd.z + dd.w * dd.w); vs = sum16(vs); const float rs = 1.f / sqrtf(vs * (1.f / 64.f) + 64e-5f);
                const f32x4 v4 = {bf_lo(vw.x), bf_hi(vw.x), bf_lo(vw.y), bf_hi(vw.y)}, g4 = {bf_lo(gw_.x), bf_hi(gw_.x), bf_lo(gw_.y), bf_hi(gw_.y)};
                const f32x4 res = (dd * rs * lg4 + lb4 + v4 * bs) * g4;
                u32x2 w; w.x = pk2(res.x, res.y); w.y = pk2(res.z, res.w); *(u32x2*)(OG + off) = w;
            }
        }
        asm volatile("s_waitcnt lgkmcnt(0)" ::: "memory");
        __builtin_amdgcn_s_barrier();
        asm volatile("" ::: "memory");
    }
#undef SC_DMA
#undef SC_WAIT
}
}
namespace mk {
constexpr int NPH = 27;
#ifndef MK_NBATCH
#define MK_NBATCH 8
#endif
#ifndef MK_MASK
#define MK_MASK 0xFFFFFFFFull
#endif
#ifndef MK_REP
#define MK_REP 0ull
#endif
#ifndef MK_NREP
#define MK_NREP 2
#endif
__global__ void __launch_bounds__(NTHREADS, 2) mk_fwd(Args args) {
    extern __shared__ __attribute__((aligned(16))) unsigned char lds_raw[];
    { volatile LAS unsigned* M0 = (volatile LAS unsigned*)((LAS unsigned char*)lds_raw + MISC_OFF); if (threadIdx.x < 64) M0[threadIdx.x] = 0u; }
    __syncthreads();
    const int lo = args.ph_lo, hi = args.ph_hi;
    const int wave0 = __builtin_amdgcn_readfirstlane((int)threadIdx.x >> 6);
    if (hi - lo > 1) (void)xcd_barrier_post((unsigned*)(args.ws + WS_CTL) + CW_BAR, (volatile LAS unsigned*)((LAS unsigned char*)lds_raw + MISC_OFF) + 8);
#define MKFRAME() \
        int lane_ = lane_id(), bx_ = blockIdx.x; asm volatile("" : "+v"(lane_)); asm volatile("" : "+s"(bx_)); \
        Frame F; F.lds = (LAS unsigned char*)lds_raw; F.MISC = (volatile LAS unsigned*)(F.lds + MISC_OFF); \
        F.lane = lane_; F.wave = wave0; F.tid = wave0 * 64 + lane_; F.bx = bx_; \
        F.G = gridDim.x; F.vcu = (F.G % 8 == 0) ? (bx_ % 8) * (F.G / 8) + bx_ / 8 : bx_; \
        F.gw = F.vcu * NWAVES + F.wave; F.NGW = F.G * NWAVES; \
        F.ws = args.ws; F.ctl = (unsigned*)(args.ws + WS_CTL); F.out = args.out; unsigned char* ws = F.ws; (void)ws;
#define INP(k) (args.in[k])
#define IN(k) (((MK_MASK >> (k)) & 1) && lo <= (k) && (k) < hi)
#define FORCE_BAR() do { XcdBarrier bar; bar.bar = (unsigned*)(args.ws + WS_CTL) + CW_BAR; bar.x = xb_xcc_id(); bar.st = (volatile LAS unsigned*)((LAS unsigned char*)lds_raw + MISC_OFF) + 8; xcd_barrier(bar, wave0 == 0 && lane_id() == 0); } while (0)
#define SEAM(k) do { if (lo <= (k) && (k) + 1 < hi) FORCE_BAR(); } while (0)
    if (IN(0)) { MKFRAME() asm volatile("; PHASE_BEGIN 0"); p0_prologue(F, args); }
    SEAM(0);
    if (((MK_REP >> 0) & 1) && IN(0)) { for (int rep_ = 0; rep_ < MK_NREP; ++rep_) { { MKFRAME() p0_prologue(F, args); } FORCE_BAR(); } }
    if (IN(1)) { MKFRAME() asm volatile("; PHASE_BEGIN 1"); { ProbPlain P{(const char*)(ws + WS_X0B), (const char*)(ws + WS_WIN), (size_t)256 * D * 2, (size_t)256 * D * 2}; EpiWin E{(bf16_t*)(ws + WS_GATE), (bf16_t*)(ws + WS_H2)}; run_gemm(F, 64, 11, D, D, D, P, E); } }
    SEAM(1);
    if (((MK_REP >> 1) & 1) && IN(1)) { for (int rep_ = 0; rep_ < MK_NREP; ++rep_) { { MKFRAME() { ProbPlain P{(const char*)(ws + WS_X0B), (const char*)(ws + WS_WIN), (size_t)256 * D * 2, (size_t)256 * D * 2}; EpiWin E{(bf16_t*)(ws + WS_GATE), (bf16_t*)(ws + WS_H2)}; run_gemm(F, 64, 11, D, D, D, P, E); } } FORCE_BAR(); } }
    if (IN(2)) { MKFRAME() asm volatile("; PHASE_BEGIN 2"); conv_phase(F, INP(2), INP(3)); }
    SEAM(2);
    if (((MK_REP >> 2) & 1) && IN(2)) { for (int rep_ = 0; rep_ < MK_NREP; ++rep_) { { MKFRAME() conv_phase(F, INP(2), INP(3)); } FORCE_BAR(); } }
    if (IN(3)) { MKFRAME() asm volatile("; PHASE_BEGIN 3"); { ProbGates P{(const char*)(ws + WS_XC), (const char*)(ws + WS_WG)}; EpiGates E{(const bf16_t*)(ws + WS_XC), (const float*)(ws + WS_VEC), INP(5), INP(7), (float*)(ws + WS_A), (float*)(ws + WS_U)}; run_gemm(F, 64, 11, W, 384, 384, P, E); } }
    SEAM(3);
    if (((MK_REP >> 3) & 1) && IN(3)) { for (int rep_ = 0; rep_ < MK_NREP; ++rep_) { { MKFRAME() { ProbGates P{(const char*)(ws + WS_XC), (const char*)(ws + WS_WG)}; EpiGates E{(const bf16_t*)(ws + WS_XC), (const float*)(ws + WS_VEC), INP(5), INP(7), (float*)(ws + WS_A), (float*)(ws + WS_U)}; run_gemm(F, 64, 11, W, 384, 384, P, E); } } FORCE_BAR(); } }
    if (IN(4)) { MKFRAME() asm volatile("; PHASE_BEGIN 4"); rgscan1_phase(F); }
    SEAM(4);
    if (((MK_REP >> 4) & 1) && IN(4)) { for (int rep_ = 0; rep_ < MK_NREP; ++rep_) { { MKFRAME() rgscan1_phase(F); } FORCE_BAR(); } }
    if (IN(5)) { MKFRAME() asm volatile("; PHASE_BEGIN 5"); rgscan2_phase(F); }
    SEAM(5);
    if (((MK_REP >> 5) & 1) && IN(5)) { for (int rep_ = 0; rep_ < MK_NREP; ++rep_) { { MKFRAME() rgscan2_phase(F); } FORCE_BAR(); } }
    if (IN(6)) { MKFRAME() asm volatile("; PHASE_BEGIN 6"); { ProbPlain P{(const char*)(ws + WS_Y), (const char*)(ws + WS_WOUT), (size_t)256 * W * 2, (size_t)256 * W * 2}; EpiRes E{INP(0), (float*)(ws + WS_Z0)}; run_gemm(F, 64, 4, W, W, W, P, E); } }
    SEAM(6);
    if (((MK_REP >> 6) & 1) && IN(6)) { for (int rep_ = 0; rep_ < MK_NREP; ++rep_) { { MKFRAME() { ProbPlain P{(const char*)(ws + WS_Y), (const char*)(ws + WS_WOUT), (size_t)256 * W * 2, (size_t)256 * W * 2}; EpiRes E{INP(0), (float*)(ws + WS_Z0)}; run_gemm(F, 64, 4, W, W, W, P, E); } } FORCE_BAR(); } }
    if (IN(7)) { MKFRAME() asm volatile("; PHASE_BEGIN 7"); ln_phase(F, (const float*)(ws + WS_Z0), INP(32), INP(33), (float*)(ws + WS_XF), (bf16_t*)(ws + WS_XB0)); }
    SEAM(7);
    if (((MK_REP >> 7) & 1) && IN(7)) { for (int rep_ = 0; rep_ < MK_NREP; ++rep_) { { MKFRAME() ln_phase(F, (const float*)(ws + WS_Z0), INP(32), INP(33), (float*)(ws + WS_XF), (bf16_t*)(ws + WS_XB0)); } FORCE_BAR(); } }
    if (IN(8)) { MKFRAME() asm volatile("; PHASE_BEGIN 8"); { ProbPlain P{(const char*)(ws + WS_XB0), (const char*)(ws + WS_WPEER), (size_t)256 * D * 2, (size_t)256 * D * 2}; EpiScores E{(float*)(ws + WS_SC0)}; run_gemm(F, 64, 8, D, D, D, P, E); } }
    SEAM(8);
    if (((MK_REP >> 8) & 1) && IN(8)) { for (int rep_ = 0; rep_ < MK_NREP; ++rep_) { { MKFRAME() { ProbPlain P{(const char*)(ws + WS_XB0), (const char*)(ws + WS_WPEER), (size_t)256 * D * 2, (size_t)256 * D * 2}; EpiScores E{(float*)(ws + WS_SC0)}; run_gemm(F, 64, 8, D, D, D, P, E); } } FORCE_BAR(); } }
    if (IN(9)) { MKFRAME() asm volatile("; PHASE_BEGIN 9"); topk_phase(F, (const float*)(ws + WS_SC0), (int*)(ws + WS_EID0), (float*)(ws + WS_GW0)); }
    SEAM(9);
    if (((MK_REP >> 9) & 1) && IN(9)) { for (int rep_ = 0; rep_ < MK_NREP; ++rep_) { { MKFRAME() topk_phase(F, (const float*)(ws + WS_SC0), (int*)(ws + WS_EID0), (float*)(ws + WS_GW0)); } FORCE_BAR(); } }
    if (IN(10)) { MKFRAME() asm volatile("; PHASE_BEGIN 10"); gu_phase(F, (const float*)(ws + WS_XF), (const int*)(ws + WS_EID0), (float*)(ws + WS_PART0)); }
    SEAM(10);
    if (IN(11)) { MKFRAME() asm volatile("; PHASE_BEGIN 11"); gr_phase(F, (const float*)(ws + WS_PART0), (float*)(ws + WS_GW0)); }
    SEAM(11);
    if (IN(12)) { MKFRAME() asm volatile("; PHASE_BEGIN 12"); gv_phase(F, (const float*)(ws + WS_XF), (const int*)(ws + WS_EID0), (const float*)(ws + WS_GW0), (float*)(ws + WS_ZP0)); }
    SEAM(12);
    if (IN(13)) { MKFRAME() asm volatile("; PHASE_BEGIN 13"); ln_phase(F, (const float*)(ws + WS_ZP0), INP(32) + D, INP(33) + D, (float*)(ws + WS_XF), (bf16_t*)nullptr); }
    SEAM(13);
    if (((MK_REP >> 13) & 1) && IN(13)) { for (int rep_ = 0; rep_ < MK_NREP; ++rep_) { { MKFRAME() ln_phase(F, (const float*)(ws + WS_ZP0), INP(32) + D, INP(33) + D, (float*)(ws + WS_XF), (bf16_t*)nullptr); } FORCE_BAR(); } }
    if (IN(14)) { MKFRAME() asm volatile("; PHASE_BEGIN 14"); mix_phase(F, INP(10)); }
    SEAM(14);
    if (((MK_REP >> 14) & 1) && IN(14)) { for (int rep_ = 0; rep_ < MK_NREP; ++rep_) { { MKFRAME() mix_phase(F, INP(10)); } FORCE_BAR(); } }
    if (IN(15)) { MKFRAME() asm volatile("; PHASE_BEGIN 15"); { ProbRkv P{(const char*)(ws + WS_MIX), (const char*)(ws + WS_WRKV)}; EpiRkv E{(bf16_t*)(ws + WS_R), (bf16_t*)(ws + WS_LORA)}; run_gemm(F, 64, 15, D, D, D, P, E); } }
    SEAM(15);
    if (((MK_REP >> 15) & 1) && IN(15)) { for (int rep_ = 0; rep_ < MK_NREP; ++rep_) { { MKFRAME() { ProbRkv P{(const char*)(ws + WS_MIX), (const char*)(ws + WS_WRKV)}; EpiRkv E{(bf16_t*)(ws + WS_R), (bf16_t*)(ws + WS_LORA)}; run_gemm(F, 64, 15, D, D, D, P, E); } } FORCE_BAR(); } }
    if (IN(16)) { MKFRAME() asm volatile("; PHASE_BEGIN 16"); { ProbPlain P{(const char*)(ws + WS_LORA), (const char*)(ws + WS_WL2), (size_t)256 * 256 * 2, (size_t)256 * 256 * 2}; EpiLora2 E{(float*)(ws + WS_WDEC), (bf16_t*)(ws + WS_AA), INP(14), INP(17)}; static_assert(WS_G == WS_AA + (size_t)T * D * 2, "g follows aa"); run_gemm(F, 64, 12, 256, 256, 256, P, E); } }
    SEAM(16);
    if (((MK_REP >> 16) & 1) && IN(16)) { for (int rep_ = 0; rep_ < MK_NREP; ++rep_) { { MKFRAME() { ProbPlain P{(const char*)(ws + WS_LORA), (const char*)(ws + WS_WL2), (size_t)256 * 256 * 2, (size_t)256 * 256 * 2}; EpiLora2 E{(float*)(ws + WS_WDEC), (bf16_t*)(ws + WS_AA), INP(14), INP(17)}; static_assert(WS_G == WS_AA + (size_t)T * D * 2, "g follows aa"); run_gemm(F, 64, 12, 256, 256, 256, P, E); } } FORCE_BAR(); } }
    if (IN(17)) { MKFRAME() asm volatile("; PHASE_BEGIN 17"); rwprep_phase(F, args, MK_NBATCH); }
    SEAM(17);
    if (((MK_REP >> 17) & 1) && IN(17)) { for (int rep_ = 0; rep_ < MK_NREP; ++rep_) { { MKFRAME() rwprep_phase(F, args, MK_NBATCH); } FORCE_BAR(); } }
    if (IN(18)) { MKFRAME() asm volatile("; PHASE_BEGIN 18"); rwscan2_phase(F, args, (bf16_t*)(ws + WS_OG), MK_NBATCH); }
    SEAM(18);
    if (((MK_REP >> 18) & 1) && IN(18)) { for (int rep_ = 0; rep_ < MK_NREP; ++rep_) { { MKFRAME() rwscan2_phase(F, args, (bf16_t*)(ws + WS_XB1), MK_NBATCH); } FORCE_BAR(); } }
    if (IN(19)) { MKFRAME() asm volatile("; PHASE_BEGIN 19"); { ProbPlain P{(const char*)(ws + WS_OG), (const char*)(ws + WS_WO), (size_t)256 * D * 2, (size_t)256 * D * 2}; EpiRes E{(const float*)(ws + WS_XF), (float*)(ws + WS_Z1)}; run_gemm(F, 64, 4, D, D, D, P, E); } }
    SEAM(19);
    if (((MK_REP >> 19) & 1) && IN(19)) { for (int rep_ = 0; rep_ < MK_NREP; ++rep_) { { MKFRAME() { ProbPlain P{(const char*)(ws + WS_OG), (const char*)(ws + WS_WO), (size_t)256 * D * 2, (size_t)256 * D * 2}; EpiRes E{(const float*)(ws + WS_XF), (float*)(ws + WS_Z1)}; run_gemm(F, 64, 4, D, D, D, P, E); } } FORCE_BAR(); } }
    if (IN(20)) { MKFRAME() asm volatile("; PHASE_BEGIN 20"); ln_phase(F, (const float*)(ws + WS_Z1), INP(32) + 2 * D, INP(33) + 2 * D, (float*)(ws + WS_XF), (bf16_t*)(ws + WS_XB1)); { const size_t gt_ = (size_t)F.gw * 64 + F.lane, NGT_ = (size_t)F.NGW * 64; cvt_stream_fp8(INP(30) + (size_t)16384 * D, ws + WS_UB, (size_t)16384 * D / 16, gt_, NGT_, U_SCALE); cvt_stream_fp8(INP(31) + (size_t)16384 * D, ws + WS_VB, (size_t)16384 * D / 16, gt_, NGT_, V_SCALE); } }
    SEAM(20);
    if (((MK_REP >> 20) & 1) && IN(20)) { for (int rep_ = 0; rep_ < MK_NREP; ++rep_) { { MKFRAME() ln_phase(F, (const float*)(ws + WS_Z1), INP(32) + 2 * D, INP(33) + 2 * D, (float*)(ws + WS_XF), (bf16_t*)(ws + WS_XB1)); { const size_t gt_ = (size_t)F.gw * 64 + F.lane, NGT_ = (size_t)F.NGW * 64; cvt_stream_fp8(INP(30) + (size_t)16384 * D, ws + WS_UB, (size_t)16384 * D / 16, gt_, NGT_, U_SCALE); cvt_stream_fp8(INP(31) + (size_t)16384 * D, ws + WS_VB, (size_t)16384 * D / 16, gt_, NGT_, V_SCALE); } } FORCE_BAR(); } }
    if (IN(21)) { MKFRAME() asm volatile("; PHASE_BEGIN 21"); { ProbPlain P{(const char*)(ws + WS_XB1), (const char*)(ws + WS_WPEER + (size_t)2048 * D * 2), (size_t)256 * D * 2, (size_t)256 * D * 2}; EpiScores E{(float*)(ws + WS_SC1)}; run_gemm(F, 64, 8, D, D, D, P, E); } }
    SEAM(21);
    if (((MK_REP >> 21) & 1) && IN(21)) { for (int rep_ = 0; rep_ < MK_NREP; ++rep_) { { MKFRAME() { ProbPlain P{(const char*)(ws + WS_XB1), (const char*)(ws + WS_WPEER + (size_t)2048 * D * 2), (size_t)256 * D * 2, (size_t)256 * D * 2}; EpiScores E{(float*)(ws + WS_SC1)}; run_gemm(F, 64, 8, D, D, D, P, E); } } FORCE_BAR(); } }
    if (IN(22)) { MKFRAME() asm volatile("; PHASE_BEGIN 22"); topk_phase(F, (const float*)(ws + WS_SC1), (int*)(ws + WS_EID1), (float*)(ws + WS_GW1)); }
    SEAM(22);
    if (((MK_REP >> 22) & 1) && IN(22)) { for (int rep_ = 0; rep_ < MK_NREP; ++rep_) { { MKFRAME() topk_phase(F, (const float*)(ws + WS_SC1), (int*)(ws + WS_EID1), (float*)(ws + WS_GW1)); } FORCE_BAR(); } }
    if (IN(23)) { MKFRAME() asm volatile("; PHASE_BEGIN 23"); gu_phase(F, (const float*)(ws + WS_XF), (const int*)(ws + WS_EID1), (float*)(ws + WS_PART1)); }
    SEAM(23);
    if (IN(24)) { MKFRAME() asm volatile("; PHASE_BEGIN 24"); gr_phase(F, (const float*)(ws + WS_PART1), (float*)(ws + WS_GW1)); }
    SEAM(24);
    if (IN(25)) { MKFRAME() asm volatile("; PHASE_BEGIN 25"); gv_phase(F, (const float*)(ws + WS_XF), (const int*)(ws + WS_EID1), (const float*)(ws + WS_GW1), (float*)(ws + WS_ZP1)); }
    SEAM(25);
    if (IN(26)) { MKFRAME() asm volatile("; PHASE_BEGIN 26"); ln_phase(F, (const float*)(ws + WS_ZP1), INP(32) + 3 * D, INP(33) + 3 * D, F.out, (bf16_t*)nullptr); }
    SEAM(26);
    if (((MK_REP >> 26) & 1) && IN(26)) { for (int rep_ = 0; rep_ < MK_NREP; ++rep_) { { MKFRAME() ln_phase(F, (const float*)(ws + WS_ZP1), INP(32) + 3 * D, INP(33) + 3 * D, F.out, (bf16_t*)nullptr); } FORCE_BAR(); } }
#undef INP
#undef IN
#undef SEAM
#undef FORCE_BAR
#undef MKFRAME
}

static int g_grid = 0;
static inline bool mk_setup() {
    if (g_grid == 0) {
        int dev = 0, cus = 0;
        if (hipGetDevice(&dev) != hipSuccess || hipDeviceGetAttribute(&cus, hipDeviceAttributeMultiprocessorCount, dev) != hipSuccess) { g_grid = -1; return false; }
        if (hipFuncSetAttribute((const void*)mk_fwd, hipFuncAttributeMaxDynamicSharedMemorySize, LDS_BYTES) != hipSuccess) { fprintf(stderr, "hipFuncSetAttribute failed\n"); g_grid = -1; return false; }
        (void)hipGetLastError();
        g_grid = cus;
        if (g_grid != 256) fprintf(stderr, "warning: %d CUs (kernel assumes 256 workgroups)\n", g_grid);
    }
    return g_grid > 0;
}
static inline void mk_launch(hipStream_t stream, void* const* d_in, void* d_out, void* d_ws, int lo, int hi) {
    Args a{};
    for (int i = 0; i < 34; ++i) a.in[i] = (const float*)d_in[i];
    a.out = (float*)d_out; a.ws = (unsigned char*)d_ws; a.ph_lo = lo; a.ph_hi = hi;
    hipLaunchKernelGGL(mk_fwd, dim3(g_grid), dim3(NTHREADS), LDS_BYTES, stream, a);
}
}
extern "C" void kernel_launch(void* const* d_in, const int* in_sizes, int n_in, void* d_out, int out_size, void* d_ws, size_t ws_size, hipStream_t stream) {
    (void)in_sizes; (void)n_in; (void)out_size;
    if (!mk::mk_setup()) return;
    if (ws_size < mk::WS_END) { fprintf(stderr, "workspace too small: %zu\n", ws_size); return; }
    (void)hipMemsetAsync((char*)d_ws + mk::WS_CTL, 0, mk::CTL_ZERO_BYTES, stream);
#if MK_PER_PHASE
    for (int p = 0; p < mk::NPH; ++p) mk::mk_launch(stream, d_in, d_out, d_ws, p, p + 1);
#else
    mk::mk_launch(stream, d_in, d_out, d_ws, 0, mk::NPH);
#endif
}
```

Baseline: 2.241 ms.

## Store RG-LRU gates as bf16 log-decay, bitonic top-k, prefetch RWKV epilogue loads

The RG-LRU gate epilogue now writes the log-decay and the input term as bf16 instead of fp32. The scans recompute exp from the bf16 log value, which halves scan memory traffic at the cost of lower precision in the recurrence. The PEER top-k replaces per-element insertion sorts with bitonic sort-and-merge networks over 16-element groups. The RWKV scan epilogue waves preload the next chunk's v/g values and the group-norm params into registers to hide global latency. It also adds debug repeat and ablation hooks that are off by default.

```diff
diff --git a/kernel.hip b/kernel.hip
--- a/kernel.hip
+++ b/kernel.hip
@@ -383,7 +383,7 @@
                     u32x4 w; w.x = cvt_pk_bf16(v0[0], v0[1]); w.y = cvt_pk_bf16(v0[2], v0[3]); w.z = cvt_pk_bf16(v1[0], v1[1]); w.w = cvt_pk_bf16(v1[2], v1[3]);
                     *(u32x4*)(base + (size_t)(row0 + ai * 128 + m * 16) * W + col) = w; } }
     } };
-struct EpiGates { static constexpr bool PERM = false; const bf16_t* xc; const float* sl; const float* ba; const float* bx; float* a; float* uo;
+struct EpiGates { static constexpr bool PERM = false; const bf16_t* xc; const float* sl; const float* ba; const float* bx; bf16_t* a; bf16_t* uo;
     __device__ __forceinline__ void operator()(const f32x4 (&acc)[2][2][4][2], const pg8::Unit& u, int wr, int wc, int fr, int fq) const {
         const int row0 = u.pm * 256 + wr * 64 + fr;
 #pragma unroll
@@ -397,8 +397,8 @@
                     const f32x4 pa = acc[ai][0][m][n] + ba4, px = acc[ai][1][m][n] + bx4; f32x4 av, uv; const f32x4 xs = {bf_lo(xw.x), bf_hi(xw.x), bf_lo(xw.y), bf_hi(xw.y)};
 #pragma unroll
                     for (int j = 0; j < 4; ++j) { const float r = fast_sigmoid(pa[j]), ig = fast_sigmoid(px[j]); const float la = s4[j] * r; const float aa = fast_exp(la);
-                        av[j] = aa; uv[j] = sqrtf(fmaxf(1.f - aa * aa, 0.f)) * ig * xs[j]; }
-                    *(f32x4*)(a + off) = av; *(f32x4*)(uo + off) = uv; __builtin_amdgcn_sched_barrier(0); }
+                        av[j] = la; uv[j] = sqrtf(fmaxf(1.f - aa * aa, 0.f)) * ig * xs[j]; }
+                    { u32x2 w1; w1.x = pk2(av[0], av[1]); w1.y = pk2(av[2], av[3]); *(u32x2*)(a + off) = w1; u32x2 w2; w2.x = pk2(uv[0], uv[1]); w2.y = pk2(uv[2], uv[3]); *(u32x2*)(uo + off) = w2; } __builtin_amdgcn_sched_barrier(0); }
                 asm volatile("" ::: "memory"); }
     } };
 struct EpiRes { static constexpr bool PERM = false; const float* res; float* z;
@@ -501,24 +501,26 @@
 }
 constexpr int RG_CH = 32, RG_NCH = S / RG_CH;
 __device__ __forceinline__ void rgscan1_phase(Frame& F) {
-    const float* a = (const float*)(F.ws + WS_A); const float* u = (const float*)(F.ws + WS_U); float* agg = (float*)(F.ws + WS_AGG);
+    const bf16_t* a = (const bf16_t*)(F.ws + WS_A); const bf16_t* u = (const bf16_t*)(F.ws + WS_U); float* agg = (float*)(F.ws + WS_AGG);
     for (int it = F.gw; it < NB * RG_NCH * 11; it += F.NGW) {
         const int cg = it % 11, ch = (it / 11) % RG_NCH, b = it / (11 * RG_NCH), c = cg * 128 + 2 * F.lane; const size_t t0 = (size_t)b * S + (size_t)ch * RG_CH;
-        f32x2 P = {1.f, 1.f}, H = {0.f, 0.f};
+        f32x2 P = {0.f, 0.f}, H = {0.f, 0.f};
 #pragma unroll 8
-        for (int s = 0; s < RG_CH; ++s) { const f32x2 av = *(const f32x2*)(a + (t0 + s) * W + c), uv = *(const f32x2*)(u + (t0 + s) * W + c); H = av * H + uv; P = P * av; }
+        for (int s = 0; s < RG_CH; ++s) { const unsigned aw = *(const unsigned*)(a + (t0 + s) * W + c), uw = *(const unsigned*)(u + (t0 + s) * W + c); const f32x2 la = {bf_lo(aw), bf_hi(aw)}, uv = {bf_lo(uw), bf_hi(uw)};
+            const f32x2 av = {fast_exp(la.x), fast_exp(la.y)}; H = av * H + uv; P = P + la; }
+        P = (f32x2){fast_exp(P.x), fast_exp(P.y)};
         const size_t o = (size_t)(b * RG_NCH + ch) * W + c; *(f32x2*)(agg + o) = P; *(f32x2*)(agg + o + (size_t)NB * RG_NCH * W) = H;
     }
 }
 __device__ __forceinline__ void rgscan2_phase(Frame& F) {
-    const float* a = (const float*)(F.ws + WS_A); const float* u = (const float*)(F.ws + WS_U); const float* agg = (const float*)(F.ws + WS_AGG);
+    const bf16_t* a = (const bf16_t*)(F.ws + WS_A); const bf16_t* u = (const bf16_t*)(F.ws + WS_U); const float* agg = (const float*)(F.ws + WS_AGG);
     const bf16_t* gate = (const bf16_t*)(F.ws + WS_GATE); bf16_t* y = (bf16_t*)(F.ws + WS_Y);
     for (int it = F.gw; it < NB * RG_NCH * 11; it += F.NGW) {
         const int cg = it % 11, ch = (it / 11) % RG_NCH, b = it / (11 * RG_NCH), c = cg * 128 + 2 * F.lane; const size_t t0 = (size_t)b * S + (size_t)ch * RG_CH;
         f32x2 H = {0.f, 0.f};
         for (int j = 0; j < ch; ++j) { const size_t o = (size_t)(b * RG_NCH + j) * W + c; const f32x2 Pj = *(const f32x2*)(agg + o), Hj = *(const f32x2*)(agg + o + (size_t)NB * RG_NCH * W); H = Pj * H + Hj; }
 #pragma unroll 8
-        for (int s = 0; s < RG_CH; ++s) { const size_t o = (t0 + s) * W + c; const f32x2 av = *(const f32x2*)(a + o), uv = *(const f32x2*)(u + o); H = av * H + uv;
+        for (int s = 0; s < RG_CH; ++s) { const size_t o = (t0 + s) * W + c; const unsigned aw = *(const unsigned*)(a + o), uw = *(const unsigned*)(u + o); const f32x2 av = {fast_exp(bf_lo(aw)), fast_exp(bf_hi(aw))}, uv = {bf_lo(uw), bf_hi(uw)}; H = av * H + uv;
             const unsigned gw_ = *(const unsigned*)(gate + o); *(unsigned*)(y + o) = pk2(H.x * bf_lo(gw_), H.y * bf_hi(gw_)); }
     }
 }
@@ -536,28 +538,62 @@
             *(f32x4*)(xf + (size_t)m * D + c) = o; if (xb) { u32x2 w; w.x = pk2(o.x, o.y); w.y = pk2(o.z, o.w); *(u32x2*)(xb + (size_t)m * D + c) = w; } }
     }
 }
-__device__ __forceinline__ void ins16(float (&s)[16], float x) {
-#pragma unroll
-    for (int i = 0; i < 16; ++i) { const float hi = fmaxf(s[i], x); x = fminf(s[i], x); s[i] = hi; }
+__device__ __forceinline__ void ce_desc(float& a, float& b) { const float hi = fmaxf(a, b), lo = fminf(a, b); a = hi; b = lo; }
+__device__ __forceinline__ void sort16_desc(float (&a)[16]) {
+#pragma unroll
+    for (int k = 2; k <= 16; k <<= 1)
+#pragma unroll
+        for (int j = k >> 1; j > 0; j >>= 1)
+#pragma unroll
+            for (int i = 0; i < 16; ++i) { const int l = i ^ j; if (l > i) { if ((i & k) == 0) ce_desc(a[i], a[l]); else ce_desc(a[l], a[i]); } }
+}
+__device__ __forceinline__ void merge_top16(float (&t)[16], const float (&b)[16]) {
+#pragma unroll
+    for (int i = 0; i < 16; ++i) t[i] = fmaxf(t[i], b[15 - i]);
+#pragma unroll
+    for (int j = 8; j > 0; j >>= 1)
+#pragma unroll
+        for (int i = 0; i < 16; ++i) { const int l = i ^ j; if (l > i) ce_desc(t[i], t[l]); }
+}
+__device__ __forceinline__ float pack_idx7(float v, int n) { return __builtin_bit_cast(float, (__builtin_bit_cast(unsigned, v) & ~127u) | (unsigned)(127 - n)); }
+__device__ __forceinline__ void top16_of_128(float (&s)[16], const float* p) {
+    { float g[16];
+#pragma unroll
+      for (int i = 0; i < 16; ++i) g[i] = pack_idx7(p[(size_t)i * 64], i);
+      sort16_desc(g);
+#pragma unroll
+      for (int i = 0; i < 16; ++i) s[i] = g[i]; }
+#pragma unroll 1
+    for (int grp = 1; grp < 8; ++grp) { float g[16];
+#pragma unroll
+        for (int i = 0; i < 16; ++i) g[i] = pack_idx7(p[(size_t)(16 * grp + i) * 64], 16 * grp + i);
+        sort16_desc(g); merge_top16(s, g); }
 }
 __device__ __forceinline__ void topk_phase(Frame& F, const float* sc, int* eid, float* gwt) {
     for (int it = F.gw; it < (T / 64) * 8; it += F.NGW) {
         const int tb = it >> 3, h = it & 7, t = tb * 64 + F.lane;
         float s0[16], s1[16];
-#pragma unroll
-        for (int i = 0; i < 16; ++i) { s0[i] = -__builtin_inff(); s1[i] = -__builtin_inff(); }
-        const float* p0 = sc + ((size_t)(tb * 16 + 2 * h) * 128) * 64 + F.lane; const float* p1 = p0 + 128 * 64;
-#pragma unroll 4
-        for (int n = 0; n < 128; ++n) { const float v = p0[(size_t)n * 64]; ins16(s0, __builtin_bit_cast(float, (__builtin_bit_cast(unsigned, v) & ~127u) | (unsigned)(127 - n))); }
-#pragma unroll 4
-        for (int n = 0; n < 128; ++n) { const float v = p1[(size_t)n * 64]; ins16(s1, __builtin_bit_cast(float, (__builtin_bit_cast(unsigned, v) & ~127u) | (unsigned)(127 - n))); }
+        const float* p0 = sc + ((size_t)(tb * 16 + 2 * h) * 128) * 64 + F.lane;
+        top16_of_128(s0, p0); top16_of_128(s1, p0 + 128 * 64);
         float tt[16];
-#pragma unroll
-        for (int i = 0; i < 16; ++i) tt[i] = -__builtin_inff();
-#pragma unroll
-        for (int i = 0; i < 16; ++i)
-#pragma unroll
-            for (int j = 0; j < 16; ++j) if ((i + 1) * (j + 1) <= 16) { const float c = s0[i] + s1[j]; ins16(tt, __builtin_bit_cast(float, (__builtin_bit_cast(unsigned, c) & ~255u) | (unsigned)(255 - (i * 16 + j)))); }
+        { float g[16];
+#define PAIR(i, j) __builtin_bit_cast(float, (__builtin_bit_cast(unsigned, s0[i] + s1[j]) & ~255u) | (unsigned)(255 - ((i) * 16 + (j))))
+          const float NI = -__builtin_inff();
+          g[0] = PAIR(0,0); g[1] = PAIR(0,1); g[2] = PAIR(0,2); g[3] = PAIR(0,3); g[4] = PAIR(0,4); g[5] = PAIR(0,5); g[6] = PAIR(0,6); g[7] = PAIR(0,7);
+          g[8] = PAIR(0,8); g[9] = PAIR(0,9); g[10] = PAIR(0,10); g[11] = PAIR(0,11); g[12] = PAIR(0,12); g[13] = PAIR(0,13); g[14] = PAIR(0,14); g[15] = PAIR(0,15);
+          sort16_desc(g);
+#pragma unroll
+          for (int i = 0; i < 16; ++i) tt[i] = g[i];
+          g[0] = PAIR(1,0); g[1] = PAIR(1,1); g[2] = PAIR(1,2); g[3] = PAIR(1,3); g[4] = PAIR(1,4); g[5] = PAIR(1,5); g[6] = PAIR(1,6); g[7] = PAIR(1,7);
+          g[8] = PAIR(2,0); g[9] = PAIR(2,1); g[10] = PAIR(2,2); g[11] = PAIR(2,3); g[12] = PAIR(2,4); g[13] = PAIR(3,0); g[14] = PAIR(3,1); g[15] = PAIR(3,2);
+          sort16_desc(g); merge_top16(tt, g);
+          g[0] = PAIR(3,3); g[1] = PAIR(4,0); g[2] = PAIR(4,1); g[3] = PAIR(4,2); g[4] = PAIR(5,0); g[5] = PAIR(5,1); g[6] = PAIR(6,0); g[7] = PAIR(6,1);
+          g[8] = PAIR(7,0); g[9] = PAIR(7,1); g[10] = PAIR(8,0); g[11] = PAIR(9,0); g[12] = PAIR(10,0); g[13] = PAIR(11,0); g[14] = PAIR(12,0); g[15] = PAIR(13,0);
+          sort16_desc(g); merge_top16(tt, g);
+          g[0] = PAIR(14,0); g[1] = PAIR(15,0); g[2] = NI; g[3] = NI; g[4] = NI; g[5] = NI; g[6] = NI; g[7] = NI; g[8] = NI; g[9] = NI; g[10] = NI; g[11] = NI; g[12] = NI; g[13] = NI; g[14] = NI; g[15] = NI;
+          ce_desc(g[0], g[1]); merge_top16(tt, g);
+#undef PAIR
+        }
         float e[16], sum = 0.f;
 #pragma unroll
         for (int r = 0; r < 16; ++r) { e[r] = fast_exp(tt[r] - tt[0]); sum += e[r]; }
@@ -798,7 +834,7 @@
 }
 
 constexpr int SC_OBUF = 4 * PK_BYTES, SC_BON = SC_OBUF + 2 * 8192;
-__device__ __forceinline__ void rwscan2_phase(Frame& F, const Args& args, bf16_t* OG, const int nbatch) {
+template <int DBGMODE = 0> __device__ __forceinline__ void rwscan2_phase(Frame& F, const Args& args, bf16_t* OG, const int nbatch) {
     const int bx = F.bx; if (bx >= nbatch * NH) return;
     const int b = bx >> 4, h = bx & 15, lane = F.lane, r = lane & 31, hh = lane >> 5, wave = F.wave;
     const bf16_t* Vt_ = (const bf16_t*)(F.ws + WS_V); const bf16_t* G = (const bf16_t*)(F.ws + WS_G);
@@ -810,13 +846,17 @@
 #define SC_WAIT(k) do { if (wave == 6) { if ((k) == 2) asm volatile("s_waitcnt vmcnt(28)" ::: "memory"); else if ((k) == 1) asm volatile("s_waitcnt vmcnt(14)" ::: "memory"); else asm volatile("s_waitcnt vmcnt(0)" ::: "memory"); } \
         else { if ((k) == 2) asm volatile("s_waitcnt vmcnt(26)" ::: "memory"); else if ((k) == 1) asm volatile("s_waitcnt vmcnt(13)" ::: "memory"); else asm volatile("s_waitcnt vmcnt(0)" ::: "memory"); } } while (0)
     f32x16 Z0 = F16ZERO, Z1 = F16ZERO;
+    const int eu0 = ((wave - 2) & 3) * 64 + lane, eu1 = eu0 + 256;
+    u32x2 ev0 = {0u, 0u}, eg0 = ev0, ev1 = ev0, eg1 = ev0; f32x4 elg0 = {0.f, 0.f, 0.f, 0.f}, elb0 = elg0, elg1 = elg0, elb1 = elg0;
+    if (wave >= 2 && wave < 6) { elg0 = *(const f32x4*)(args.in[25] + h * 64 + 4 * (eu0 & 15)); elb0 = *(const f32x4*)(args.in[26] + h * 64 + 4 * (eu0 & 15)); elg1 = *(const f32x4*)(args.in[25] + h * 64 + 4 * (eu1 & 15)); elb1 = *(const f32x4*)(args.in[26] + h * 64 + 4 * (eu1 & 15)); }
     if (wave >= 6) { SC_DMA(0); SC_DMA(1); SC_DMA(2); SC_WAIT(2); }
     asm volatile("" ::: "memory"); __builtin_amdgcn_s_barrier(); asm volatile("" ::: "memory");
     for (int c = 0; c <= RW_NCH; ++c) {
         if (wave >= 6) {
+            if (DBGMODE == 1) {} else
             if (c + 3 < RW_NCH) { SC_DMA(c + 3); SC_WAIT(2); } else if (c + 2 < RW_NCH) { SC_WAIT(1); } else { SC_WAIT(0); }
         } else if (wave < 2) {
-            if (c < RW_NCH) {
+            if (c < RW_NCH && DBGMODE != 2) {
                 const LAS unsigned char* sl = lds + (c & 3) * PK_BYTES; const int vh = wave;
                 const bf16x8 zb0 = frag_acc(Z0, 0), zb1 = frag_acc(Z0, 1), zb2 = frag_acc(Z1, 0), zb3 = frag_acc(Z1, 1);
                 const bf16x8 vt0 = *(const LAS bf16x8*)(sl + PK_VT + (32 * vh + r) * 64 + hh * 16), vt1 = *(const LAS bf16x8*)(sl + PK_VT + (32 * vh + r) * 64 + 32 + hh * 16);
@@ -840,18 +880,23 @@
                 for (int reg = 0; reg < 16; ++reg) ob[((reg & 3) + 8 * (reg >> 2) + 4 * hh) * 64 + 32 * vh + r] = O[reg];
                 if (vh == 0 && lane < 32) ((LAS float*)(lds + SC_BON))[(c & 1) * 32 + lane] = *(const LAS float*)(sl + PK_BON + lane * 4);
             }
-        } else if (c >= 1) {
-            const LAS float* ob = (const LAS float*)(lds + SC_OBUF + ((c - 1) & 1) * 8192); const LAS float* bn = (const LAS float*)(lds + SC_BON) + ((c - 1) & 1) * 32;
-            for (int u = (wave - 2) * 64 + lane; u < 512; u += 256) {
-                const int t = u >> 4, q = u & 15, c4 = h * 64 + 4 * q; const size_t off = ((size_t)b * S + (size_t)(c - 1) * RWL + t) * D + c4;
-                const f32x4 o4 = *(const LAS f32x4*)(ob + t * 64 + 4 * q); const float bs = bn[t];
-                const u32x2 vw = *(const u32x2*)(Vt_ + off), gw_ = *(const u32x2*)(G + off); const f32x4 lg4 = *(const f32x4*)(args.in[25] + c4), lb4 = *(const f32x4*)(args.in[26] + c4);
-                float sm = (o4.x + o4.y) + (o4.z + o4.w); sm = sum16(sm); const float mu = sm * (1.f / 64.f); const f32x4 dd = o4 - mu;
-                float vs = (dd.x * dd.x + dd.y * dd.y) + (dd.z * dd.z + dd.w * dd.w); vs = sum16(vs); const float rs = 1.f / sqrtf(vs * (1.f / 64.f) + 64e-5f);
-                const f32x4 v4 = {bf_lo(vw.x), bf_hi(vw.x), bf_lo(vw.y), bf_hi(vw.y)}, g4 = {bf_lo(gw_.x), bf_hi(gw_.x), bf_lo(gw_.y), bf_hi(gw_.y)};
-                const f32x4 res = (dd * rs * lg4 + lb4 + v4 * bs) * g4;
-                u32x2 w; w.x = pk2(res.x, res.y); w.y = pk2(res.z, res.w); *(u32x2*)(OG + off) = w;
+        } else {
+            u32x2 nv0 = ev0, ng0 = eg0, nv1 = ev1, ng1 = eg1;
+            if (c < RW_NCH) { const size_t o0 = ((size_t)b * S + (size_t)c * RWL + (eu0 >> 4)) * D + h * 64 + 4 * (eu0 & 15), o1 = ((size_t)b * S + (size_t)c * RWL + (eu1 >> 4)) * D + h * 64 + 4 * (eu1 & 15);
+                nv0 = *(const u32x2*)(Vt_ + o0); ng0 = *(const u32x2*)(G + o0); nv1 = *(const u32x2*)(Vt_ + o1); ng1 = *(const u32x2*)(G + o1); }
+            if (c >= 1 && DBGMODE != 3) {
+                const LAS float* ob = (const LAS float*)(lds + SC_OBUF + ((c - 1) & 1) * 8192); const LAS float* bn = (const LAS float*)(lds + SC_BON) + ((c - 1) & 1) * 32;
+#pragma unroll
+                for (int k2 = 0; k2 < 2; ++k2) { const int u = k2 ? eu1 : eu0, t = u >> 4, q = u & 15, c4 = h * 64 + 4 * q; const size_t off = ((size_t)b * S + (size_t)(c - 1) * RWL + t) * D + c4;
+                    const f32x4 o4 = *(const LAS f32x4*)(ob + t * 64 + 4 * q); const float bs = bn[t];
+                    const u32x2 vw = k2 ? ev1 : ev0, gw_ = k2 ? eg1 : eg0; const f32x4 lg4 = k2 ? elg1 : elg0, lb4 = k2 ? elb1 : elb0;
+                    float sm = (o4.x + o4.y) + (o4.z + o4.w); sm = sum16(sm); const float mu = sm * (1.f / 64.f); const f32x4 dd = o4 - mu;
+                    float vs = (dd.x * dd.x + dd.y * dd.y) + (dd.z * dd.z + dd.w * dd.w); vs = sum16(vs); const float rs = 1.f / sqrtf(vs * (1.f / 64.f) + 64e-5f);
+                    const f32x4 v4 = {bf_lo(vw.x), bf_hi(vw.x), bf_lo(vw.y), bf_hi(vw.y)}, g4 = {bf_lo(gw_.x), bf_hi(gw_.x), bf_lo(gw_.y), bf_hi(gw_.y)};
+                    const f32x4 res = (dd * rs * lg4 + lb4 + v4 * bs) * g4;
+                    u32x2 w; w.x = pk2(res.x, res.y); w.y = pk2(res.z, res.w); *(u32x2*)(OG + off) = w; }
             }
+            ev0 = nv0; eg0 = ng0; ev1 = nv1; eg1 = ng1;
         }
         asm volatile("s_waitcnt lgkmcnt(0)" ::: "memory");
         __builtin_amdgcn_s_barrier();
@@ -874,6 +919,9 @@
 #endif
 #ifndef MK_NREP
 #define MK_NREP 2
+#endif
+#ifndef MK_SCANDBG
+#define MK_SCANDBG 0
 #endif
 __global__ void __launch_bounds__(NTHREADS, 2) mk_fwd(Args args) {
     extern __shared__ __attribute__((aligned(16))) unsigned char lds_raw[];
@@ -902,9 +950,9 @@
     if (IN(2)) { MKFRAME() asm volatile("; PHASE_BEGIN 2"); conv_phase(F, INP(2), INP(3)); }
     SEAM(2);
     if (((MK_REP >> 2) & 1) && IN(2)) { for (int rep_ = 0; rep_ < MK_NREP; ++rep_) { { MKFRAME() conv_phase(F, INP(2), INP(3)); } FORCE_BAR(); } }
-    if (IN(3)) { MKFRAME() asm volatile("; PHASE_BEGIN 3"); { ProbGates P{(const char*)(ws + WS_XC), (const char*)(ws + WS_WG)}; EpiGates E{(const bf16_t*)(ws + WS_XC), (const float*)(ws + WS_VEC), INP(5), INP(7), (float*)(ws + WS_A), (float*)(ws + WS_U)}; run_gemm(F, 64, 11, W, 384, 384, P, E); } }
+    if (IN(3)) { MKFRAME() asm volatile("; PHASE_BEGIN 3"); { ProbGates P{(const char*)(ws + WS_XC), (const char*)(ws + WS_WG)}; EpiGates E{(const bf16_t*)(ws + WS_XC), (const float*)(ws + WS_VEC), INP(5), INP(7), (bf16_t*)(ws + WS_A), (bf16_t*)(ws + WS_U)}; run_gemm(F, 64, 11, W, 384, 384, P, E); } }
     SEAM(3);
-    if (((MK_REP >> 3) & 1) && IN(3)) { for (int rep_ = 0; rep_ < MK_NREP; ++rep_) { { MKFRAME() { ProbGates P{(const char*)(ws + WS_XC), (const char*)(ws + WS_WG)}; EpiGates E{(const bf16_t*)(ws + WS_XC), (const float*)(ws + WS_VEC), INP(5), INP(7), (float*)(ws + WS_A), (float*)(ws + WS_U)}; run_gemm(F, 64, 11, W, 384, 384, P, E); } } FORCE_BAR(); } }
+    if (((MK_REP >> 3) & 1) && IN(3)) { for (int rep_ = 0; rep_ < MK_NREP; ++rep_) { { MKFRAME() { ProbGates P{(const char*)(ws + WS_XC), (const char*)(ws + WS_WG)}; EpiGates E{(const bf16_t*)(ws + WS_XC), (const float*)(ws + WS_VEC), INP(5), INP(7), (bf16_t*)(ws + WS_A), (bf16_t*)(ws + WS_U)}; run_gemm(F, 64, 11, W, 384, 384, P, E); } } FORCE_BAR(); } }
     if (IN(4)) { MKFRAME() asm volatile("; PHASE_BEGIN 4"); rgscan1_phase(F); }
     SEAM(4);
     if (((MK_REP >> 4) & 1) && IN(4)) { for (int rep_ = 0; rep_ < MK_NREP; ++rep_) { { MKFRAME() rgscan1_phase(F); } FORCE_BAR(); } }
@@ -925,10 +973,12 @@
     if (((MK_REP >> 9) & 1) && IN(9)) { for (int rep_ = 0; rep_ < MK_NREP; ++rep_) { { MKFRAME() topk_phase(F, (const float*)(ws + WS_SC0), (int*)(ws + WS_EID0), (float*)(ws + WS_GW0)); } FORCE_BAR(); } }
     if (IN(10)) { MKFRAME() asm volatile("; PHASE_BEGIN 10"); gu_phase(F, (const float*)(ws + WS_XF), (const int*)(ws + WS_EID0), (float*)(ws + WS_PART0)); }
     SEAM(10);
+    if (((MK_REP >> 10) & 1) && IN(10)) { for (int rep_ = 0; rep_ < MK_NREP; ++rep_) { { MKFRAME() gu_phase(F, (const float*)(ws + WS_XF), (const int*)(ws + WS_EID0), (float*)(ws + WS_PART0)); } FORCE_BAR(); } }
     if (IN(11)) { MKFRAME() asm volatile("; PHASE_BEGIN 11"); gr_phase(F, (const float*)(ws + WS_PART0), (float*)(ws + WS_GW0)); }
     SEAM(11);
     if (IN(12)) { MKFRAME() asm volatile("; PHASE_BEGIN 12"); gv_phase(F, (const float*)(ws + WS_XF), (const int*)(ws + WS_EID0), (const float*)(ws + WS_GW0), (float*)(ws + WS_ZP0)); }
     SEAM(12);
+    if (((MK_REP >> 12) & 1) && IN(12)) { for (int rep_ = 0; rep_ < MK_NREP; ++rep_) { { MKFRAME() gv_phase(F, (const float*)(ws + WS_XF), (const int*)(ws + WS_EID0), (const float*)(ws + WS_GW0), (float*)(ws + WS_ZP0)); } FORCE_BAR(); } }
     if (IN(13)) { MKFRAME() asm volatile("; PHASE_BEGIN 13"); ln_phase(F, (const float*)(ws + WS_ZP0), INP(32) + D, INP(33) + D, (float*)(ws + WS_XF), (bf16_t*)nullptr); }
     SEAM(13);
     if (((MK_REP >> 13) & 1) && IN(13)) { for (int rep_ = 0; rep_ < MK_NREP; ++rep_) { { MKFRAME() ln_phase(F, (const float*)(ws + WS_ZP0), INP(32) + D, INP(33) + D, (float*)(ws + WS_XF), (bf16_t*)nullptr); } FORCE_BAR(); } }
@@ -946,7 +996,7 @@
     if (((MK_REP >> 17) & 1) && IN(17)) { for (int rep_ = 0; rep_ < MK_NREP; ++rep_) { { MKFRAME() rwprep_phase(F, args, MK_NBATCH); } FORCE_BAR(); } }
     if (IN(18)) { MKFRAME() asm volatile("; PHASE_BEGIN 18"); rwscan2_phase(F, args, (bf16_t*)(ws + WS_OG), MK_NBATCH); }
     SEAM(18);
-    if (((MK_REP >> 18) & 1) && IN(18)) { for (int rep_ = 0; rep_ < MK_NREP; ++rep_) { { MKFRAME() rwscan2_phase(F, args, (bf16_t*)(ws + WS_XB1), MK_NBATCH); } FORCE_BAR(); } }
+    if (((MK_REP >> 18) & 1) && IN(18)) { for (int rep_ = 0; rep_ < MK_NREP; ++rep_) { { MKFRAME() rwscan2_phase<MK_SCANDBG>(F, args, (bf16_t*)(ws + WS_XB1), MK_NBATCH); } FORCE_BAR(); } }
     if (IN(19)) { MKFRAME() asm volatile("; PHASE_BEGIN 19"); { ProbPlain P{(const char*)(ws + WS_OG), (const char*)(ws + WS_WO), (size_t)256 * D * 2, (size_t)256 * D * 2}; EpiRes E{(const float*)(ws + WS_XF), (float*)(ws + WS_Z1)}; run_gemm(F, 64, 4, D, D, D, P, E); } }
     SEAM(19);
     if (((MK_REP >> 19) & 1) && IN(19)) { for (int rep_ = 0; rep_ < MK_NREP; ++rep_) { { MKFRAME() { ProbPlain P{(const char*)(ws + WS_OG), (const char*)(ws + WS_WO), (size_t)256 * D * 2, (size_t)256 * D * 2}; EpiRes E{(const float*)(ws + WS_XF), (float*)(ws + WS_Z1)}; run_gemm(F, 64, 4, D, D, D, P, E); } } FORCE_BAR(); } }
@@ -961,10 +1011,12 @@
     if (((MK_REP >> 22) & 1) && IN(22)) { for (int rep_ = 0; rep_ < MK_NREP; ++rep_) { { MKFRAME() topk_phase(F, (const float*)(ws + WS_SC1), (int*)(ws + WS_EID1), (float*)(ws + WS_GW1)); } FORCE_BAR(); } }
     if (IN(23)) { MKFRAME() asm volatile("; PHASE_BEGIN 23"); gu_phase(F, (const float*)(ws + WS_XF), (const int*)(ws + WS_EID1), (float*)(ws + WS_PART1)); }
     SEAM(23);
+    if (((MK_REP >> 23) & 1) && IN(23)) { for (int rep_ = 0; rep_ < MK_NREP; ++rep_) { { MKFRAME() gu_phase(F, (const float*)(ws + WS_XF), (const int*)(ws + WS_EID1), (float*)(ws + WS_PART1)); } FORCE_BAR(); } }
     if (IN(24)) { MKFRAME() asm volatile("; PHASE_BEGIN 24"); gr_phase(F, (const float*)(ws + WS_PART1), (float*)(ws + WS_GW1)); }
     SEAM(24);
     if (IN(25)) { MKFRAME() asm volatile("; PHASE_BEGIN 25"); gv_phase(F, (const float*)(ws + WS_XF), (const int*)(ws + WS_EID1), (const float*)(ws + WS_GW1), (float*)(ws + WS_ZP1)); }
     SEAM(25);
+    if (((MK_REP >> 25) & 1) && IN(25)) { for (int rep_ = 0; rep_ < MK_NREP; ++rep_) { { MKFRAME() gv_phase(F, (const float*)(ws + WS_XF), (const int*)(ws + WS_EID1), (const float*)(ws + WS_GW1), (float*)(ws + WS_ZP1)); } FORCE_BAR(); } }
     if (IN(26)) { MKFRAME() asm volatile("; PHASE_BEGIN 26"); ln_phase(F, (const float*)(ws + WS_ZP1), INP(32) + 3 * D, INP(33) + 3 * D, F.out, (bf16_t*)nullptr); }
     SEAM(26);
     if (((MK_REP >> 26) & 1) && IN(26)) { for (int rep_ = 0; rep_ < MK_NREP; ++rep_) { { MKFRAME() ln_phase(F, (const float*)(ws + WS_ZP1), INP(32) + 3 * D, INP(33) + 3 * D, F.out, (bf16_t*)nullptr); } FORCE_BAR(); } }
```

Result: faster. 2.119 ms (-5.4%).
